# Kernel tuning notes

Hardware: AMD Instinct MI355X
Metric: run time of the kernel (lower is better)

## Reference

```python
"""Two layers of a hybrid autoregressive decoder trunk with parallel head groups (Hymba-style).

Each layer has three sandwich-normalised sub-layers:
  1. hybrid mixer: one combined input projection whose columns are partitioned among
     A) multi-scale causal pooling mixer (PoolFormer style, windows 2/4/8/16, 4 channel groups),
     B) Conformer convolution module (GLU -> causal depthwise conv width 31 -> LayerNorm -> swish -> pointwise),
     C) native sparse attention (compressed / gathered top-k selected / sliding-window branches, gated),
     outputs concatenated over head groups -> one output projection.
  2. cross-attention (4 heads) into 256 memory tokens.
  3. dense squared-ReLU MLP (hidden 4*D_MODEL).
A learned T5 relative-position bias table (32 buckets x 8 heads) shared by both layers is added to
all three NSA branches' logits.

Inputs:  x (BATCH, SEQ, D_MODEL), mem (BATCH, 256, D_MODEL), parameters stacked over DEPTH.
Output:  (BATCH, SEQ, D_MODEL) residual stream after DEPTH layers.
"""
import math
import jax, jax.numpy as jnp
from jax import lax
import numpy as np

D_MODEL = 1024
BATCH = 8
SEQ = 8192
DEPTH = 2

N_MEM = 256
D_MIX = D_MODEL
POOL_WIDTH = D_MIX // 4
POOL_WINDOWS = (2, 4, 8, 16)
POOL_GROUP = POOL_WIDTH // 4
CONV_WIDTH = D_MIX // 4
CONV_KSIZE = 31
NSA_WIDTH = D_MIX - POOL_WIDTH - CONV_WIDTH
HEAD_DIM = 64
N_HEADS = NSA_WIDTH // HEAD_DIM
N_KV = 2
Q_PER_KV = N_HEADS // N_KV
KV_WIDTH = N_KV * HEAD_DIM
CMP_LEN = 32
CMP_STRIDE = 16
CMP_HIDDEN = 256
SEL_BLOCK = 64
N_SELECT = 16
WINDOW = 512
Q_BLOCK = 128
N_BRANCH = 3
N_BUCKETS = 32
MAX_EXACT = 16
MAX_DISTANCE = 128
XA_HEADS = 4
XA_HEAD_DIM = D_MODEL // XA_HEADS
D_FF = 4 * D_MODEL
EPS = 1e-6
NEG_INF = -1e30
FORCE = 1e30
IN_SPLITS = (POOL_WIDTH, 2 * CONV_WIDTH, NSA_WIDTH, 6 * KV_WIDTH, N_HEADS * N_BRANCH)
D_IN = POOL_WIDTH + 2 * CONV_WIDTH + NSA_WIDTH + 6 * KV_WIDTH + N_HEADS * N_BRANCH


def rms_norm(x, g):
    xf = x.astype(jnp.float32)
    y = xf * lax.rsqrt(jnp.mean(xf * xf, axis=-1, keepdims=True) + EPS)
    return (y * g.astype(jnp.float32)).astype(x.dtype)


def layer_norm(x, g, b):
    xf = x.astype(jnp.float32)
    mu = jnp.mean(xf, axis=-1, keepdims=True)
    var = jnp.mean(jnp.square(xf - mu), axis=-1, keepdims=True)
    y = (xf - mu) * lax.rsqrt(var + EPS) * g.astype(jnp.float32) + b.astype(jnp.float32)
    return y.astype(x.dtype)


def masked_softmax(logits, mask):
    p = jax.nn.softmax(jnp.where(mask, logits, NEG_INF), axis=-1)
    return jnp.where(mask, p, 0.0)


def rel_bucket(dist):
    n = jnp.maximum(dist, 0)
    nf = jnp.maximum(n, 1).astype(jnp.float32)
    large = MAX_EXACT + (jnp.log(nf / MAX_EXACT) / math.log(MAX_DISTANCE / MAX_EXACT)
                         * (N_BUCKETS - MAX_EXACT)).astype(jnp.int32)
    return jnp.where(n < MAX_EXACT, n, jnp.minimum(large, N_BUCKETS - 1))


def pool_mixer(u, w, scale):
    S = u.shape[1]
    uf = u.astype(jnp.float32)
    csum = jnp.cumsum(uf, axis=1)
    t1 = jnp.arange(1, S + 1, dtype=jnp.float32)
    outs = []
    for g, win in enumerate(POOL_WINDOWS):
        sl = slice(g * POOL_GROUP, (g + 1) * POOL_GROUP)
        cg = csum[..., sl]
        prev = jnp.pad(cg, ((0, 0), (win, 0), (0, 0)))[:, :S]
        mean = (cg - prev) / jnp.minimum(t1, win)[None, :, None]
        outs.append((mean - uf[..., sl]).astype(u.dtype) @ w[g])
    return jnp.concatenate(outs, axis=-1) * scale


def conv_mixer(u, conv_w, conv_b, ln_g, ln_b, pw):
    a, gate = jnp.split(u, 2, axis=-1)
    h = a * jax.nn.sigmoid(gate)
    h = lax.conv_general_dilated(
        h, conv_w[:, None, :], window_strides=(1,), padding=[(CONV_KSIZE - 1, 0)],
        dimension_numbers=('NWC', 'WIO', 'NWC'), feature_group_count=CONV_WIDTH) + conv_b
    h = jax.nn.silu(layer_norm(h, ln_g, ln_b))
    return h @ pw


def compress(kv, pos, w1, w2):
    B, S = kv.shape[0], kv.shape[1]
    nc = (S - CMP_LEN) // CMP_STRIDE + 1
    idx = jnp.arange(nc)[:, None] * CMP_STRIDE + jnp.arange(CMP_LEN)[None, :]
    blocks = kv[:, idx] + pos[None, None, :, None, :]
    flat = blocks.transpose(0, 1, 3, 2, 4).reshape(B, nc, N_KV, CMP_LEN * HEAD_DIM)
    return jax.nn.gelu(flat @ w1) @ w2


def nsa_mixer(q, k_c, v_c, k_s, v_s, k_w, v_w, gates, rel_bias,
              ck_pos, ck_w1, ck_w2, cv_pos, cv_w1, cv_w2):
    B, S = q.shape[0], q.shape[1]
    q = q.reshape(B, S, N_KV, Q_PER_KV, HEAD_DIM) * HEAD_DIM ** -0.5
    gates = gates.reshape(B, S, N_KV, Q_PER_KV, N_BRANCH)
    kc = compress(k_c, ck_pos, ck_w1, ck_w2)
    vc = compress(v_c, cv_pos, cv_w1, cv_w2)
    nc = kc.shape[1]
    n_sel = S // SEL_BLOCK
    top = min(N_SELECT, n_sel)
    ks_blocks = k_s.reshape(B, n_sel, SEL_BLOCK, N_KV, HEAD_DIM).transpose(0, 3, 1, 2, 4)
    vs_blocks = v_s.reshape(B, n_sel, SEL_BLOCK, N_KV, HEAD_DIM).transpose(0, 3, 1, 2, 4)
    kw_pad = jnp.pad(k_w, ((0, 0), (WINDOW, 0), (0, 0), (0, 0)))
    vw_pad = jnp.pad(v_w, ((0, 0), (WINDOW, 0), (0, 0), (0, 0)))
    c_start = jnp.arange(nc) * CMP_STRIDE
    c_end = c_start + CMP_LEN - 1
    s_idx = jnp.arange(n_sel)
    s_start = s_idx * SEL_BLOCK
    overlap = ((c_start[:, None] < s_start[None, :] + SEL_BLOCK)
               & (c_start[:, None] + CMP_LEN > s_start[None, :])).astype(jnp.float32)
    bias_tab = rel_bias.astype(jnp.float32).reshape(N_BUCKETS, N_KV, Q_PER_KV)
    b_ix = jnp.arange(B)[:, None, None, None]
    g_ix = jnp.arange(N_KV)[None, None, :, None]

    def block(i):
        s0 = i * Q_BLOCK
        t = s0 + jnp.arange(Q_BLOCK)
        qb = lax.dynamic_slice_in_dim(q, s0, Q_BLOCK, axis=1)
        gb = lax.dynamic_slice_in_dim(gates, s0, Q_BLOCK, axis=1)
        dist_c = t[:, None] - c_end[None, :]
        lc = (jnp.einsum('bqgrd,bcgd->bqgrc', qb, kc).astype(jnp.float32)
              + bias_tab[rel_bucket(dist_c)].transpose(0, 2, 3, 1)[None])
        pc = masked_softmax(lc, (dist_c >= 0)[:, None, None, :])
        oc = jnp.einsum('bqgrc,bcgd->bqgrd', pc.astype(vc.dtype), vc)
        imp = jnp.einsum('bqgrc,cj->bqgj', pc, overlap)
        cur = t // SEL_BLOCK
        forced = ((s_idx[None, :] == 0) | (s_idx[None, :] == cur[:, None])
                  | (s_idx[None, :] == cur[:, None] - 1))
        causal_s = s_start[None, :] <= t[:, None]
        score = jnp.where(forced[None, :, None, :], FORCE,
                          jnp.where(causal_s[None, :, None, :], imp, NEG_INF))
        _, idx = lax.top_k(score, top)
        ks_g = ks_blocks[b_ix, g_ix, idx].reshape(B, Q_BLOCK, N_KV, top * SEL_BLOCK, HEAD_DIM)
        vs_g = vs_blocks[b_ix, g_ix, idx].reshape(B, Q_BLOCK, N_KV, top * SEL_BLOCK, HEAD_DIM)
        pos_s = (idx[..., None] * SEL_BLOCK + jnp.arange(SEL_BLOCK)).reshape(
            B, Q_BLOCK, N_KV, top * SEL_BLOCK)
        dist_s = t[None, :, None, None] - pos_s
        bias_s = bias_tab[rel_bucket(dist_s), g_ix].transpose(0, 1, 2, 4, 3)
        ls = jnp.einsum('bqgrd,bqgld->bqgrl', qb, ks_g).astype(jnp.float32) + bias_s
        ps = masked_softmax(ls, (dist_s >= 0)[:, :, :, None, :])
        osl = jnp.einsum('bqgrl,bqgld->bqgrd', ps.astype(vs_g.dtype), vs_g)
        kwb = lax.dynamic_slice_in_dim(kw_pad, s0, WINDOW + Q_BLOCK, axis=1)
        vwb = lax.dynamic_slice_in_dim(vw_pad, s0, WINDOW + Q_BLOCK, axis=1)
        pos_w = s0 - WINDOW + jnp.arange(WINDOW + Q_BLOCK)
        dist_w = t[:, None] - pos_w[None, :]
        mask_w = (dist_w >= 0) & (dist_w < WINDOW) & (pos_w[None, :] >= 0)
        lw = (jnp.einsum('bqgrd,bkgd->bqgrk', qb, kwb).astype(jnp.float32)
              + bias_tab[rel_bucket(dist_w)].transpose(0, 2, 3, 1)[None])
        pw = masked_softmax(lw, mask_w[:, None, None, :])
        ow = jnp.einsum('bqgrk,bkgd->bqgrd', pw.astype(vwb.dtype), vwb)
        return gb[..., 0:1] * oc + gb[..., 1:2] * osl + gb[..., 2:3] * ow

    out = lax.map(block, jnp.arange(S // Q_BLOCK))
    return out.transpose(1, 0, 2, 3, 4, 5).reshape(B, S, NSA_WIDTH)


def setup_inputs(seed: int = 0) -> dict:
    key = jax.random.key(seed)
    ks = jax.random.split(key, 40)
    f32 = jnp.float32
    L = DEPTH

    def nrm(k, shape, fan_in):
        return jax.random.normal(k, shape, f32) * fan_in ** -0.5

    def gain(k, shape):
        return 1.0 + 0.05 * jax.random.normal(k, shape, f32)

    def small(k, shape):
        return 0.02 * jax.random.normal(k, shape, f32)

    return {
        'x': jax.random.normal(ks[0], (BATCH, SEQ, D_MODEL), f32),
        'mem': jax.random.normal(ks[1], (BATCH, N_MEM, D_MODEL), f32),
        'rel_bias': 0.5 * jax.random.normal(ks[2], (N_BUCKETS, N_HEADS), f32),
        'mix_pre_g': gain(ks[3], (L, D_MODEL)),
        'mix_post_g': gain(ks[4], (L, D_MODEL)),
        'w_in': nrm(ks[5], (L, D_MODEL, D_IN), D_MODEL),
        'pool_w': nrm(ks[6], (L, len(POOL_WINDOWS), POOL_GROUP, POOL_GROUP), POOL_GROUP),
        'pool_scale': gain(ks[7], (L, POOL_WIDTH)),
        'conv_w': nrm(ks[8], (L, CONV_KSIZE, CONV_WIDTH), CONV_KSIZE),
        'conv_b': small(ks[9], (L, CONV_WIDTH)),
        'conv_ln_g': gain(ks[10], (L, CONV_WIDTH)),
        'conv_ln_b': small(ks[11], (L, CONV_WIDTH)),
        'conv_pw': nrm(ks[12], (L, CONV_WIDTH, CONV_WIDTH), CONV_WIDTH),
        'cmp_k_pos': small(ks[13], (L, CMP_LEN, HEAD_DIM)),
        'cmp_k_w1': nrm(ks[14], (L, CMP_LEN * HEAD_DIM, CMP_HIDDEN), CMP_LEN * HEAD_DIM),
        'cmp_k_w2': nrm(ks[15], (L, CMP_HIDDEN, HEAD_DIM), CMP_HIDDEN),
        'cmp_v_pos': small(ks[16], (L, CMP_LEN, HEAD_DIM)),
        'cmp_v_w1': nrm(ks[17], (L, CMP_LEN * HEAD_DIM, CMP_HIDDEN), CMP_LEN * HEAD_DIM),
        'cmp_v_w2': nrm(ks[18], (L, CMP_HIDDEN, HEAD_DIM), CMP_HIDDEN),
        'w_out': nrm(ks[19], (L, D_MIX, D_MODEL), D_MIX),
        'xa_pre_g': gain(ks[20], (L, D_MODEL)),
        'xa_post_g': gain(ks[21], (L, D_MODEL)),
        'mem_g': gain(ks[22], (L, D_MODEL)),
        'xa_wq': nrm(ks[23], (L, D_MODEL, D_MODEL), D_MODEL),
        'xa_wk': nrm(ks[24], (L, D_MODEL, D_MODEL), D_MODEL),
        'xa_wv': nrm(ks[25], (L, D_MODEL, D_MODEL), D_MODEL),
        'xa_wo': nrm(ks[26], (L, D_MODEL, D_MODEL), D_MODEL),
        'mlp_pre_g': gain(ks[27], (L, D_MODEL)),
        'mlp_post_g': gain(ks[28], (L, D_MODEL)),
        'mlp_w1': nrm(ks[29], (L, D_MODEL, D_FF), D_MODEL),
        'mlp_w2': nrm(ks[30], (L, D_FF, D_MODEL), D_FF),
    }


def reference(x, mem, rel_bias, mix_pre_g, mix_post_g, w_in, pool_w, pool_scale,
              conv_w, conv_b, conv_ln_g, conv_ln_b, conv_pw,
              cmp_k_pos, cmp_k_w1, cmp_k_w2, cmp_v_pos, cmp_v_w1, cmp_v_w2, w_out,
              xa_pre_g, xa_post_g, mem_g, xa_wq, xa_wk, xa_wv, xa_wo,
              mlp_pre_g, mlp_post_g, mlp_w1, mlp_w2):
    B, S = x.shape[0], x.shape[1]
    M = mem.shape[1]
    offsets = [int(o) for o in np.cumsum(IN_SPLITS)[:-1]]
    for l in range(DEPTH):
        h = rms_norm(x, mix_pre_g[l])
        proj = h @ w_in[l]
        u_pool, u_conv, q, kv, gate_logits = jnp.split(proj, offsets, axis=-1)
        k_c, v_c, k_s, v_s, k_w, v_w = [a.reshape(B, S, N_KV, HEAD_DIM)
                                        for a in jnp.split(kv, 6, axis=-1)]
        y_pool = pool_mixer(u_pool, pool_w[l], pool_scale[l])
        y_conv = conv_mixer(u_conv, conv_w[l], conv_b[l], conv_ln_g[l],
                            conv_ln_b[l], conv_pw[l])
        y_nsa = nsa_mixer(q, k_c, v_c, k_s, v_s, k_w, v_w, jax.nn.sigmoid(gate_logits), rel_bias,
                          cmp_k_pos[l], cmp_k_w1[l], cmp_k_w2[l],
                          cmp_v_pos[l], cmp_v_w1[l], cmp_v_w2[l])
        mix = jnp.concatenate([y_pool, y_conv, y_nsa], axis=-1) @ w_out[l]
        x = x + rms_norm(mix, mix_post_g[l])
        h = rms_norm(x, xa_pre_g[l])
        m = rms_norm(mem, mem_g[l])
        qx = (h @ xa_wq[l]).reshape(B, S, XA_HEADS, XA_HEAD_DIM) * XA_HEAD_DIM ** -0.5
        km = (m @ xa_wk[l]).reshape(B, M, XA_HEADS, XA_HEAD_DIM)
        vm = (m @ xa_wv[l]).reshape(B, M, XA_HEADS, XA_HEAD_DIM)
        p = jax.nn.softmax(jnp.einsum('bshd,bmhd->bhsm', qx, km).astype(jnp.float32), axis=-1)
        o = jnp.einsum('bhsm,bmhd->bshd', p.astype(vm.dtype), vm).reshape(B, S, D_MODEL)
        x = x + rms_norm(o @ xa_wo[l], xa_post_g[l])
        h = rms_norm(x, mlp_pre_g[l])
        y = jnp.square(jax.nn.relu(h @ mlp_w1[l])) @ mlp_w2[l]
        x = x + rms_norm(y, mlp_post_g[l])
    return x
```

## Files before the change

kernel.hip:

```cpp
#include <hip/hip_runtime.h>
#include <hip/hip_cooperative_groups.h>
#include <cstdio>
#include <cstdint>
#include <cmath>
namespace cg = cooperative_groups;

#define LAS __attribute__((address_space(3)))
typedef unsigned short bf16_t;
typedef short bf16x8 __attribute__((ext_vector_type(8)));
typedef short s16x4 __attribute__((ext_vector_type(4)));
typedef float f32x4 __attribute__((ext_vector_type(4)));
typedef float f32x2 __attribute__((ext_vector_type(2)));
typedef float f32x16 __attribute__((ext_vector_type(16)));
typedef unsigned u32x4 __attribute__((ext_vector_type(4)));
typedef unsigned u32x2 __attribute__((ext_vector_type(2)));

constexpr int NB = 8, SEQ = 8192, DM = 1024, MTOK = NB * SEQ, DINP = 2304, FF = 4096, NMEM = 256;
constexpr float LOG2E = 1.4426950408889634f;
constexpr float EPS = 1e-6f;
constexpr float NEGV = -1e30f;

constexpr size_t MiB = 1u << 20;
constexpr size_t WS_W = 1 * MiB, WS_WL = 40 * MiB;
constexpr size_t W_IN = 0, W_OUT = 5 * MiB, W_Q = 7 * MiB, W_O = 9 * MiB, W_1 = 11 * MiB, W_2 = 19 * MiB, W_K = 27 * MiB, W_V = 29 * MiB,
                 W_CK1 = 31 * MiB, W_CV1 = 32 * MiB, W_CK2 = 33 * MiB, W_CV2 = 33 * MiB + 128 * 1024, W_POOL = 33 * MiB + 256 * 1024,
                 W_CPW = 33 * MiB + 384 * 1024, W_CB1K = 33 * MiB + 512 * 1024, W_CB1V = 33 * MiB + 516 * 1024, W_MEMN = 34 * MiB;
constexpr size_t WS_KM = 82 * MiB, WS_VMT = 90 * MiB;
constexpr size_t WS_KCRAW = 100 * MiB, WS_VCRAW = 117 * MiB;
constexpr size_t WS_HIDK = 134 * MiB, WS_HIDV = 138 * MiB, WS_KC = 142 * MiB, WS_VC = 146 * MiB;
constexpr size_t WS_XN = 160 * MiB, WS_MIX = 288 * MiB, WS_BIG = 416 * MiB;
constexpr size_t WS_PROJ = WS_BIG, WS_CAT = 704 * MiB, WS_ACT = 832 * MiB, WS_HID = WS_BIG;
constexpr size_t WS_END = 928 * MiB;

constexpr int LDS_BYTES = 153600;
constexpr int MISC_OFF = 152576;
constexpr int XS_OFF = 131072;

__device__ __forceinline__ unsigned f2bf(float f) { unsigned u = __builtin_bit_cast(unsigned, f); return (u + 0x7fffu + ((u >> 16) & 1u)) >> 16; }
__device__ __forceinline__ unsigned pk2(float lo, float hi) { return f2bf(lo) | (f2bf(hi) << 16); }
__device__ __forceinline__ float bf2f(unsigned short b) { return __builtin_bit_cast(float, (unsigned)b << 16); }
__device__ __forceinline__ unsigned cvt_pk_bf16(float lo, float hi) { unsigned r; asm volatile("v_cvt_pk_bf16_f32 %0, %1, %2" : "=v"(r) : "v"(lo), "v"(hi)); return r; }
__device__ __forceinline__ float wave_sum(float v) {
#pragma unroll
    for (int o = 1; o < 64; o <<= 1) v += __shfl_xor(v, o);
    return v;
}
__device__ __forceinline__ float ex2(float x) { return __builtin_amdgcn_exp2f(x); }
__device__ __forceinline__ int opaque_tid() { int t = threadIdx.x; asm volatile("" : "+v"(t)); return t; }

namespace pg8 {
constexpr int BM = 256, BK = 64, HALF = 128, HTB = HALF * BK * 2, STAGE_BYTES = 8 * HTB, NXCD = 8, WGM = 8;
__host__ __device__ __forceinline__ int lds_byte(int r, int c) { const int st = (r >> 4) * 2 + (c >> 5), rr = r & 15, cc = c & 31, ob = rr * 64 + cc * 2; return st * 1024 + (ob ^ (((ob >> 9) & 1) << 5)); }
__host__ __device__ __forceinline__ void stage_rc(int b, int& R, int& C) { const int st = b / 1024, sb = b % 1024, swz = sb ^ (((sb >> 9) & 1) << 5); R = (st >> 1) * 16 + swz / 64; C = (st & 1) * 32 + (swz % 64) / 2; }
__host__ __device__ __forceinline__ int perm32(int rho) { const int n = rho >> 4, i = rho & 15; return 8 * (i >> 2) + 4 * n + (i & 3); }

struct Unit { int pm, pn; };
struct Gemm {
    const bf16_t* A; const bf16_t* Bt; int lda, ldb, K; size_t a_pn, b_pn, b_batch; int mtpb;
    __device__ __forceinline__ const char* a_ptr(const Unit& u) const { return (const char*)(A + (size_t)u.pm * BM * lda + (size_t)u.pn * a_pn); }
    __device__ __forceinline__ const char* b_ptr(const Unit& u) const { return (const char*)(Bt + (size_t)u.pn * b_pn + (size_t)(u.pm / mtpb) * b_batch); }
};
struct StaticOrder {
    int nM, nN, nwg, G, c;
    __device__ void init(int M, int N, int G_, int c_) { nM = M / BM; nN = N / BM; nwg = nM * nN; G = G_; c = c_; }
    __device__ bool next(int i, Unit& u) const {
        const long L = (long)i * G + c; if (L >= nwg) return false;
        int wgid = (int)L; { const int q = nwg / NXCD, r = nwg % NXCD, xcd = wgid % NXCD, off = wgid / NXCD; wgid = (xcd < r ? xcd * (q + 1) : r * (q + 1) + (xcd - r) * q) + off; }
        const int nig = WGM * nN, gid = wgid / nig, fm = gid * WGM, gsz = (nM - fm) < WGM ? (nM - fm) : WGM;
        u.pm = fm + ((wgid % nig) % gsz); u.pn = (wgid % nig) / gsz; return true;
    }
};

struct Epi {
    bf16_t* O; int ldc; const float* bias; int act; int sc_lo, sc_hi; float sc;
    __device__ __forceinline__ void operator()(f32x4 (&acc)[2][2][4][2], const Unit& u, int wr, int wc, int fr, int fq, LAS unsigned char* xs) const {
        const int row0 = u.pm * BM + wr * 64 + fr; const int col0 = u.pn * BM + wc * 32 + 8 * fq;
        const float s = (u.pn >= sc_lo && u.pn < sc_hi) ? sc : 1.f;
        if (act == 3) {
            LAS f32x2* XS = (LAS f32x2*)xs;
            float mloc[2][4];
#pragma unroll
            for (int ai = 0; ai < 2; ++ai)
#pragma unroll
                for (int m = 0; m < 4; ++m) {
                    float mx = NEGV;
#pragma unroll
                    for (int bj = 0; bj < 2; ++bj)
#pragma unroll
                        for (int n = 0; n < 2; ++n) { const f32x4 x = acc[ai][bj][m][n]; mx = fmaxf(mx, fmaxf(fmaxf(x[0], x[1]), fmaxf(x[2], x[3]))); }
                    mx = fmaxf(mx, __shfl_xor(mx, 16)); mx = fmaxf(mx, __shfl_xor(mx, 32));
                    float sm = 0.f;
#pragma unroll
                    for (int bj = 0; bj < 2; ++bj)
#pragma unroll
                        for (int n = 0; n < 2; ++n) { f32x4 x = acc[ai][bj][m][n]; x[0] = ex2(x[0] - mx); x[1] = ex2(x[1] - mx); x[2] = ex2(x[2] - mx); x[3] = ex2(x[3] - mx); acc[ai][bj][m][n] = x; sm += (x[0] + x[1]) + (x[2] + x[3]); }
                    sm += __shfl_xor(sm, 16); sm += __shfl_xor(sm, 32);
                    mloc[ai][m] = mx;
                    if (fq == 0) XS[(ai * HALF + wr * 64 + m * 16 + fr) * 4 + wc] = (f32x2){mx, sm};
                }
            asm volatile("s_waitcnt lgkmcnt(0)" ::: "memory"); __builtin_amdgcn_s_barrier(); asm volatile("" ::: "memory");
#pragma unroll
            for (int ai = 0; ai < 2; ++ai)
#pragma unroll
                for (int m = 0; m < 4; ++m) {
                    const int r = ai * HALF + wr * 64 + m * 16 + fr;
                    const f32x2 a = XS[r * 4 + 0], b = XS[r * 4 + 1], c = XS[r * 4 + 2], d = XS[r * 4 + 3];
                    const float mt = fmaxf(fmaxf(a.x, b.x), fmaxf(c.x, d.x));
                    const float l = a.y * ex2(a.x - mt) + b.y * ex2(b.x - mt) + c.y * ex2(c.x - mt) + d.y * ex2(d.x - mt);
                    const float f = ex2(mloc[ai][m] - mt) / l;
                    bf16_t* rowp = O + (size_t)(row0 + ai * HALF + m * 16) * ldc + col0;
#pragma unroll
                    for (int bj = 0; bj < 2; ++bj) { const f32x4 v0 = acc[ai][bj][m][0] * f, v1 = acc[ai][bj][m][1] * f;
                        u32x4 w; w.x = cvt_pk_bf16(v0[0], v0[1]); w.y = cvt_pk_bf16(v0[2], v0[3]); w.z = cvt_pk_bf16(v1[0], v1[1]); w.w = cvt_pk_bf16(v1[2], v1[3]);
                        *(u32x4*)(rowp + bj * HALF) = w; }
                }
            return;
        }
        f32x4 bv[2][2];
#pragma unroll
        for (int bj = 0; bj < 2; ++bj)
#pragma unroll
            for (int n = 0; n < 2; ++n) bv[bj][n] = bias ? *(const f32x4*)(bias + col0 + bj * HALF + 4 * n) : (f32x4){0.f, 0.f, 0.f, 0.f};
#pragma unroll
        for (int ai = 0; ai < 2; ++ai)
#pragma unroll
            for (int m = 0; m < 4; ++m) { bf16_t* rowp = O + (size_t)(row0 + ai * HALF + m * 16) * ldc + col0;
#pragma unroll
                for (int bj = 0; bj < 2; ++bj) { f32x4 v0 = acc[ai][bj][m][0] + bv[bj][0], v1 = acc[ai][bj][m][1] + bv[bj][1];
                    if (act == 1) {
#pragma unroll
                        for (int e = 0; e < 4; ++e) { float a = fmaxf(v0[e], 0.f), b = fmaxf(v1[e], 0.f); v0[e] = a * a; v1[e] = b * b; }
                    } else if (act == 2) {
#pragma unroll
                        for (int e = 0; e < 4; ++e) { float a = v0[e], b = v1[e];
                            float ua = 1.5957691216f * (a + 0.044715f * a * a * a), ub = 1.5957691216f * (b + 0.044715f * b * b * b);
                            v0[e] = a / (1.f + __expf(-ua)); v1[e] = b / (1.f + __expf(-ub)); }
                    }
                    v0 = v0 * s; v1 = v1 * s; u32x4 w; w.x = cvt_pk_bf16(v0[0], v0[1]); w.y = cvt_pk_bf16(v0[2], v0[3]); w.z = cvt_pk_bf16(v1[0], v1[1]); w.w = cvt_pk_bf16(v1[2], v1[3]);
                    *(u32x4*)(rowp + bj * HALF) = w; } }
    }
};

__device__ __forceinline__ void gemm_phase(LAS unsigned char* lds, const Gemm g, const StaticOrder& S, const Epi& E) {
    const int tid = opaque_tid(), wid = __builtin_amdgcn_readfirstlane(tid >> 6), lane = tid & 63, wr = wid >> 2, wc = wid & 3, fr = lane & 15, fq = lane >> 4;
    const int K = g.K, nt = K / BK;
    unsigned voffA[2], voffB[2];
#pragma unroll
    for (int i = 0; i < 2; ++i) { int R, C; stage_rc(tid * 16 + i * 8192, R, C); const int Rb = (R & ~31) + perm32(R & 31);
        voffA[i] = (unsigned)(R * g.lda + C) * 2u; voffB[i] = (unsigned)(Rb * g.ldb + C) * 2u; }
    const size_t kstep = (size_t)(BK * 2);
    const size_t hA = (size_t)HALF * g.lda * 2, hB = (size_t)HALF * g.ldb * 2;
    const unsigned ldsw = (unsigned)wid * 1024u;
    const int aoff = lds_byte(wr * 64 + fr, fq * 8), boff = lds_byte(wc * 32 + fr, fq * 8);
#define PG8_SA(b, h) (((b) * 2 + (h)) * HTB)
#define PG8_SB(b, h) ((4 + (b) * 2 + (h)) * HTB)
#define PG8_STAGE(bufoff, gbase, voff) do { _Pragma("unroll") for (int _i = 0; _i < 2; ++_i) \
        __builtin_amdgcn_global_load_lds((const unsigned*)((const char*)(gbase) + (voff)[_i]), (LAS unsigned*)(lds + (bufoff) + ldsw + _i * 8192), 16, 0, 0); } while (0)
#define PG8_LDA(dst, b, h) do { _Pragma("unroll") for (int m = 0; m < 4; ++m) _Pragma("unroll") for (int k = 0; k < 2; ++k) dst[m][k] = *(const LAS bf16x8*)(lds + PG8_SA(b, h) + aoff + m * 2048 + k * 1024); } while (0)
#define PG8_LDB(dst, b, h) do { _Pragma("unroll") for (int n = 0; n < 2; ++n) _Pragma("unroll") for (int k = 0; k < 2; ++k) dst[n][k] = *(const LAS bf16x8*)(lds + PG8_SB(b, h) + boff + n * 2048 + k * 1024); } while (0)
#define PG8_MMA(ai, bj, At, Bt) do { __builtin_amdgcn_s_setprio(1); _Pragma("unroll") for (int m = 0; m < 4; ++m) _Pragma("unroll") for (int n = 0; n < 2; ++n) _Pragma("unroll") for (int k = 0; k < 2; ++k) \
        acc[ai][bj][m][n] = __builtin_amdgcn_mfma_f32_16x16x32_bf16(Bt[n][k], At[m][k], acc[ai][bj][m][n], 0, 0, 0); __builtin_amdgcn_s_setprio(0); } while (0)
#define PG8_WAIT_V(n) asm volatile("s_waitcnt vmcnt(" #n ")" ::: "memory")
#define PG8_WAIT_L(n) asm volatile("s_waitcnt lgkmcnt(" #n ")" ::: "memory")
#define PG8_BAR __builtin_amdgcn_s_barrier()
#define PG8_SCHED __builtin_amdgcn_sched_barrier(0)
    Unit cur, nxt; int ui = 0;
    if (!S.next(0, cur)) return;
    f32x4 acc[2][2][4][2];
#pragma unroll
    for (int a = 0; a < 2; ++a)
#pragma unroll
        for (int b = 0; b < 2; ++b)
#pragma unroll
            for (int m = 0; m < 4; ++m)
#pragma unroll
                for (int n = 0; n < 2; ++n) acc[a][b][m][n] = (f32x4){0.f, 0.f, 0.f, 0.f};
    bf16x8 At[4][2], B0[2][2], B1[2][2];
    const char* cA = g.a_ptr(cur); const char* cB = g.b_ptr(cur);
    PG8_STAGE(PG8_SB(0, 0), cB, voffB); PG8_STAGE(PG8_SB(0, 1), cB + hB, voffB); PG8_STAGE(PG8_SA(0, 0), cA, voffA); PG8_STAGE(PG8_SA(0, 1), cA + hA, voffA);
    if (wr == 1) PG8_BAR;
    PG8_WAIT_V(2); PG8_BAR;
    PG8_STAGE(PG8_SB(1, 0), cB + kstep, voffB); PG8_STAGE(PG8_SA(1, 0), cA + kstep, voffA); PG8_STAGE(PG8_SB(1, 1), cB + hB + kstep, voffB);
    PG8_WAIT_V(6); PG8_BAR;
    for (;;) {
        const bool has_next = S.next(ui + 1, nxt);
        const char* nA = has_next ? g.a_ptr(nxt) : cA; const char* nB = has_next ? g.b_ptr(nxt) : cB;
        for (int t = 0; t < nt; t += 2) {
            const bool last = (t == nt - 2);
            const char* a1 = cA + (size_t)(t + 1) * kstep;
            const char* a2 = last ? nA : cA + (size_t)(t + 2) * kstep; const char* b2 = last ? nB : cB + (size_t)(t + 2) * kstep;
            const char* a3 = a2 + kstep; const char* b3 = b2 + kstep;
            PG8_LDB(B0, 0, 0); PG8_LDB(B1, 0, 1); PG8_SCHED; PG8_LDA(At, 0, 0); PG8_STAGE(PG8_SA(1, 1), a1 + hA, voffA);
            PG8_WAIT_V(8); PG8_WAIT_L(0); PG8_BAR; PG8_MMA(0, 0, At, B0); PG8_MMA(0, 1, At, B1); PG8_BAR; PG8_SCHED;
            PG8_LDA(At, 0, 1); PG8_STAGE(PG8_SB(0, 0), b2, voffB); PG8_STAGE(PG8_SB(0, 1), b2 + hB, voffB); PG8_STAGE(PG8_SA(0, 0), a2, voffA);
            PG8_WAIT_V(8); PG8_WAIT_L(0); PG8_BAR; PG8_MMA(1, 0, At, B0); PG8_MMA(1, 1, At, B1); PG8_BAR; PG8_SCHED;
            PG8_LDB(B0, 1, 0); PG8_LDB(B1, 1, 1); PG8_SCHED; PG8_LDA(At, 1, 0); PG8_STAGE(PG8_SA(0, 1), a2 + hA, voffA);
            PG8_WAIT_V(8); PG8_WAIT_L(0); PG8_BAR; PG8_MMA(0, 0, At, B0); PG8_MMA(0, 1, At, B1); PG8_BAR; PG8_SCHED;
            PG8_LDA(At, 1, 1); PG8_STAGE(PG8_SB(1, 0), b3, voffB); PG8_STAGE(PG8_SB(1, 1), b3 + hB, voffB); PG8_STAGE(PG8_SA(1, 0), a3, voffA);
            PG8_WAIT_V(8); PG8_WAIT_L(0); PG8_BAR; PG8_MMA(1, 0, At, B0); PG8_MMA(1, 1, At, B1); PG8_BAR; PG8_SCHED;
        }
        if (wr == 0) PG8_BAR;
        E(acc, cur, wr, wc, fr, fq, lds + XS_OFF);
        if (!has_next) break;
#pragma unroll
        for (int a = 0; a < 2; ++a)
#pragma unroll
            for (int b = 0; b < 2; ++b)
#pragma unroll
                for (int m = 0; m < 4; ++m)
#pragma unroll
                    for (int n = 0; n < 2; ++n) acc[a][b][m][n] = (f32x4){0.f, 0.f, 0.f, 0.f};
        cur = nxt; cA = nA; cB = nB; ++ui;
        if (wr == 1) PG8_BAR;
    }
    PG8_WAIT_V(0);
    PG8_BAR;
#undef PG8_SA
#undef PG8_SB
#undef PG8_STAGE
#undef PG8_LDA
#undef PG8_LDB
#undef PG8_MMA
#undef PG8_WAIT_V
#undef PG8_WAIT_L
#undef PG8_BAR
#undef PG8_SCHED
}
}

struct Params {
    const float* in[31];
    float* out;
    unsigned char* ws;
    int ph_lo, ph_hi;
};
enum { I_X = 0, I_MEM, I_RELB, I_MIXPRE, I_MIXPOST, I_WIN, I_POOLW, I_POOLS, I_CONVW, I_CONVB, I_CLNG, I_CLNB, I_CPW, I_CKPOS, I_CKW1, I_CKW2,
       I_CVPOS, I_CVW1, I_CVW2, I_WOUT, I_XAPRE, I_XAPOST, I_MEMG, I_WQ, I_WK, I_WV, I_WO, I_MLPPRE, I_MLPPOST, I_W1, I_W2 };

__device__ __forceinline__ void tr_item(const float* W, int K, int N, int Npad, bf16_t* WT, LAS float* scr, int item, int lane) {
    const int nblk = Npad / 32, kb = item / nblk, nb = item % nblk, k0 = 64 * kb, n0 = 32 * nb;
    const int nn = n0 + (lane & 31);
#pragma unroll 8
    for (int i = 0; i < 32; ++i) { const int kk = 2 * i + (lane >> 5); scr[kk * 33 + (lane & 31)] = (nn < N) ? W[(size_t)(k0 + kk) * N + nn] : 0.f; }
    asm volatile("s_waitcnt lgkmcnt(0)" ::: "memory");
    const int c = lane & 7;
#pragma unroll
    for (int j = 0; j < 4; ++j) { const int n = (lane >> 3) + 8 * j; const LAS float* s = scr + (8 * c) * 33 + n;
        u32x4 o; o.x = pk2(s[0 * 33], s[1 * 33]); o.y = pk2(s[2 * 33], s[3 * 33]); o.z = pk2(s[4 * 33], s[5 * 33]); o.w = pk2(s[6 * 33], s[7 * 33]);
        *(u32x4*)(WT + (size_t)(n0 + n) * K + k0 + 8 * c) = o; }
    asm volatile("s_waitcnt lgkmcnt(0)" ::: "memory");
}
__device__ __forceinline__ void rms_row_to_bf16(const float* xrow, const float* g, bf16_t* orow, int lane) {
    const f32x4* xr = (const f32x4*)xrow + lane; const f32x4* gr = (const f32x4*)g + lane;
    f32x4 v[4]; float s = 0.f;
#pragma unroll
    for (int j = 0; j < 4; ++j) { v[j] = xr[64 * j]; s += (v[j].x * v[j].x + v[j].y * v[j].y) + (v[j].z * v[j].z + v[j].w * v[j].w); }
    const float rstd = 1.f / sqrtf(wave_sum(s) * (1.f / DM) + EPS);
    u32x2* o8 = (u32x2*)orow + lane;
#pragma unroll
    for (int j = 0; j < 4; ++j) { const f32x4 gg = gr[64 * j]; u32x2 w; w.x = pk2(v[j].x * rstd * gg.x, v[j].y * rstd * gg.y); w.y = pk2(v[j].z * rstd * gg.z, v[j].w * rstd * gg.w); o8[64 * j] = w; }
}

__device__ __forceinline__ void prologue_phase(const Params& p, LAS unsigned char* lds, int vcu, int G) {
    const int tid = opaque_tid(), lane = tid & 63, wave = tid >> 6;
    LAS float* scr = (LAS float*)(lds + wave * 16384);
    const int gw = vcu * 8 + wave, NGW = G * 8;
    unsigned char* ws = p.ws;
    constexpr int I_IN = 16 * 72, I_SQ = 16 * 32, I_1 = 16 * 128, I_2 = 64 * 32, I_C1 = 32 * 8, I_C2 = 4 * 8, I_PW = 4 * 8;
    constexpr int PER_L = I_IN + 5 * I_SQ + I_1 + I_2 + 2 * I_C1 + 2 * I_C2 + I_PW;
    for (int it = gw; it < 2 * PER_L; it += NGW) {
        const int l = it / PER_L; int r = it % PER_L; unsigned char* wl = ws + WS_W + (size_t)l * WS_WL;
        if (r < I_IN) { tr_item(p.in[I_WIN] + (size_t)l * DM * 2072, DM, 2072, DINP, (bf16_t*)(wl + W_IN), scr, r, lane); continue; } r -= I_IN;
        if (r < I_SQ) { tr_item(p.in[I_WOUT] + (size_t)l * DM * DM, DM, DM, DM, (bf16_t*)(wl + W_OUT), scr, r, lane); continue; } r -= I_SQ;
        if (r < I_SQ) { tr_item(p.in[I_WQ] + (size_t)l * DM * DM, DM, DM, DM, (bf16_t*)(wl + W_Q), scr, r, lane); continue; } r -= I_SQ;
        if (r < I_SQ) { tr_item(p.in[I_WO] + (size_t)l * DM * DM, DM, DM, DM, (bf16_t*)(wl + W_O), scr, r, lane); continue; } r -= I_SQ;
        if (r < I_SQ) { tr_item(p.in[I_WK] + (size_t)l * DM * DM, DM, DM, DM, (bf16_t*)(wl + W_K), scr, r, lane); continue; } r -= I_SQ;
        if (r < I_SQ) { tr_item(p.in[I_WV] + (size_t)l * DM * DM, DM, DM, DM, (bf16_t*)(wl + W_V), scr, r, lane); continue; } r -= I_SQ;
        if (r < I_1) { tr_item(p.in[I_W1] + (size_t)l * DM * FF, DM, FF, FF, (bf16_t*)(wl + W_1), scr, r, lane); continue; } r -= I_1;
        if (r < I_2) { tr_item(p.in[I_W2] + (size_t)l * FF * DM, FF, DM, DM, (bf16_t*)(wl + W_2), scr, r, lane); continue; } r -= I_2;
        if (r < I_C1) { tr_item(p.in[I_CKW1] + (size_t)l * 2048 * 256, 2048, 256, 256, (bf16_t*)(wl + W_CK1), scr, r, lane); continue; } r -= I_C1;
        if (r < I_C1) { tr_item(p.in[I_CVW1] + (size_t)l * 2048 * 256, 2048, 256, 256, (bf16_t*)(wl + W_CV1), scr, r, lane); continue; } r -= I_C1;
        if (r < I_C2) { tr_item(p.in[I_CKW2] + (size_t)l * 256 * 64, 256, 64, 256, (bf16_t*)(wl + W_CK2), scr, r, lane); continue; } r -= I_C2;
        if (r < I_C2) { tr_item(p.in[I_CVW2] + (size_t)l * 256 * 64, 256, 64, 256, (bf16_t*)(wl + W_CV2), scr, r, lane); continue; } r -= I_C2;
        tr_item(p.in[I_CPW] + (size_t)l * 256 * 256, 256, 256, 256, (bf16_t*)(wl + W_CPW), scr, r, lane);
    }
    for (int e = vcu * 512 + tid; e < 2 * 65536; e += G * 512) {
        const int l = e >> 16, n = (e >> 8) & 255, k = e & 255;
        float v = 0.f;
        if ((n >> 6) == (k >> 6)) v = p.in[I_POOLW][(size_t)l * 16384 + (n >> 6) * 4096 + (k & 63) * 64 + (n & 63)] * p.in[I_POOLS][l * 256 + n];
        ((bf16_t*)(ws + WS_W + (size_t)l * WS_WL + W_POOL))[n * 256 + k] = (bf16_t)f2bf(v);
    }
    for (int it = vcu; it < 16; it += G) {
        const int l = it >> 3, kv = (it >> 2) & 1, nc = it & 3;
        const float* pos = p.in[kv ? I_CVPOS : I_CKPOS] + (size_t)l * 2048;
        const float* w1 = p.in[kv ? I_CVW1 : I_CKW1] + (size_t)l * 2048 * 256;
        const int ks = tid >> 6, n = nc * 64 + (tid & 63);
        float a = 0.f;
        for (int k = ks * 256; k < ks * 256 + 256; ++k) a += pos[k] * w1[(size_t)k * 256 + n];
        LAS float* red = (LAS float*)(lds + 131072);
        red[ks * 64 + (tid & 63)] = a;
        __syncthreads();
        if (tid < 64) { float s = 0.f;
#pragma unroll
            for (int q = 0; q < 8; ++q) s += red[q * 64 + tid];
            ((float*)(ws + WS_W + (size_t)l * WS_WL + (kv ? W_CB1V : W_CB1K)))[nc * 64 + tid] = s; }
        __syncthreads();
    }
    for (int m = gw; m < 2 * NB * NMEM; m += NGW) { const int l = m / (NB * NMEM), r = m % (NB * NMEM);
        rms_row_to_bf16(p.in[I_MEM] + (size_t)r * DM, p.in[I_MEMG] + l * DM, (bf16_t*)(ws + WS_W + (size_t)l * WS_WL + W_MEMN) + (size_t)r * DM, lane); }
    for (int m = gw; m < MTOK; m += NGW) rms_row_to_bf16(p.in[I_X] + (size_t)m * DM, p.in[I_MIXPRE], (bf16_t*)(ws + WS_XN) + (size_t)m * DM, lane);
}

__device__ __forceinline__ void rowwise_phase(const float* xsrc, float* xdst, const bf16_t* mix, const float* gpost, const float* gnext, bf16_t* xn, int vcu, int G) {
    const int tid = opaque_tid(), lane = tid & 63, wave = tid >> 6;
    const int gw = vcu * 8 + wave, NGW = G * 8;
    f32x4 xa[4]; u32x2 ma[4];
    if (gw < MTOK) {
#pragma unroll
        for (int j = 0; j < 4; ++j) { xa[j] = ((const f32x4*)(xsrc + (size_t)gw * DM))[lane + 64 * j]; ma[j] = ((const u32x2*)(mix + (size_t)gw * DM))[lane + 64 * j]; }
    }
    for (int m = gw; m < MTOK; m += NGW) {
        f32x4 xb[4]; u32x2 mb[4]; const int mn = m + NGW;
        if (mn < MTOK) {
#pragma unroll
            for (int j = 0; j < 4; ++j) { xb[j] = ((const f32x4*)(xsrc + (size_t)mn * DM))[lane + 64 * j]; mb[j] = ((const u32x2*)(mix + (size_t)mn * DM))[lane + 64 * j]; }
        } else {
#pragma unroll
            for (int j = 0; j < 4; ++j) { xb[j] = xa[j]; mb[j] = ma[j]; }
        }
        f32x4 y[4], x[4]; float s = 0.f;
#pragma unroll
        for (int j = 0; j < 4; ++j) { const u32x2 w = ma[j]; x[j] = xa[j];
            y[j].x = __builtin_bit_cast(float, w.x << 16); y[j].y = __builtin_bit_cast(float, w.x & 0xffff0000u); y[j].z = __builtin_bit_cast(float, w.y << 16); y[j].w = __builtin_bit_cast(float, w.y & 0xffff0000u);
            s += (y[j].x * y[j].x + y[j].y * y[j].y) + (y[j].z * y[j].z + y[j].w * y[j].w); }
        const float rstd = 1.f / sqrtf(wave_sum(s) * (1.f / DM) + EPS);
        float s2 = 0.f;
#pragma unroll
        for (int j = 0; j < 4; ++j) { const f32x4 gg = ((const f32x4*)gpost)[lane + 64 * j]; x[j] = x[j] + y[j] * rstd * gg;
            s2 += (x[j].x * x[j].x + x[j].y * x[j].y) + (x[j].z * x[j].z + x[j].w * x[j].w);
            ((f32x4*)(xdst + (size_t)m * DM))[lane + 64 * j] = x[j]; }
        if (gnext) {
            const float r2 = 1.f / sqrtf(wave_sum(s2) * (1.f / DM) + EPS);
            u32x2* o8 = (u32x2*)(xn + (size_t)m * DM) + lane;
#pragma unroll
            for (int j = 0; j < 4; ++j) { const f32x4 gg = ((const f32x4*)gnext)[lane + 64 * j]; u32x2 w; w.x = pk2(x[j].x * r2 * gg.x, x[j].y * r2 * gg.y); w.y = pk2(x[j].z * r2 * gg.z, x[j].w * r2 * gg.w); o8[64 * j] = w; }
        }
#pragma unroll
        for (int j = 0; j < 4; ++j) { xa[j] = xb[j]; ma[j] = mb[j]; }
    }
}

__device__ __forceinline__ void prep_phase(const Params& p, int l, LAS unsigned char* lds, int vcu, int G) {
    const int tid = opaque_tid(), lane = tid & 63, wave = tid >> 6;
    const bf16_t* PROJ = (const bf16_t*)(p.ws + WS_PROJ); bf16_t* ACT = (bf16_t*)(p.ws + WS_ACT);
    bf16_t* KCR = (bf16_t*)(p.ws + WS_KCRAW); bf16_t* VCR = (bf16_t*)(p.ws + WS_VCRAW);
    LAS bf16_t* hT = (LAS bf16_t*)lds;
    LAS float* cv = (LAS float*)(lds + 49152);
    const float* cw = p.in[I_CONVW] + (size_t)l * 31 * 256; const float* cb = p.in[I_CONVB] + l * 256;
    const float* lg = p.in[I_CLNG] + l * 256; const float* lb = p.in[I_CLNB] + l * 256;
    for (int u = vcu; u < MTOK / 64; u += G) {
        const int b = u >> 7, t0 = (u & 127) * 64; const size_t R0 = (size_t)b * SEQ + t0;
        for (int it = tid; it < 94 * 32; it += 512) { const int jr = it >> 5, ch = (it & 31) * 8; const int t = t0 - 30 + jr;
            u32x4 o = (u32x4){0u, 0u, 0u, 0u};
            if (t >= 0) { const bf16_t* rp = PROJ + ((size_t)b * SEQ + t) * DINP; const u32x4 a = *(const u32x4*)(rp + 256 + ch), gt = *(const u32x4*)(rp + 512 + ch);
#pragma unroll
                for (int e = 0; e < 4; ++e) { const unsigned aw = a[e], gw_ = gt[e];
                    const float a0 = __builtin_bit_cast(float, aw << 16), a1 = __builtin_bit_cast(float, aw & 0xffff0000u), g0 = __builtin_bit_cast(float, gw_ << 16), g1 = __builtin_bit_cast(float, gw_ & 0xffff0000u);
                    o[e] = pk2(a0 / (1.f + __expf(-g0)), a1 / (1.f + __expf(-g1))); } }
            *(LAS u32x4*)(hT + jr * 256 + ch) = o; }
        { const int c = tid & 255, half = tid >> 8; const int w = 2 << (c >> 6);
          const bf16_t* up = PROJ + (size_t)b * SEQ * DINP + c;
          float sum = 0.f; const int ts = t0 + half * 32;
          for (int d = 1; d < w; ++d) { const int t = ts - d; if (t >= 0) sum += bf2f(up[(size_t)t * DINP]); }
          for (int i = 0; i < 32; ++i) { const int t = ts + i; const float ut = bf2f(up[(size_t)t * DINP]); sum += ut;
              const int cnt = (t + 1 < w) ? (t + 1) : w; const float d = sum / (float)cnt - ut;
              ACT[((size_t)b * SEQ + t) * 512 + c] = (bf16_t)f2bf(d);
              const int tb = t - w + 1; if (tb >= 0) sum -= bf2f(up[(size_t)tb * DINP]); } }
        for (int it = tid; it < 64 * 32; it += 512) { const int i = it >> 5, cc = it & 31; const int which = cc >> 4, g = (cc >> 3) & 1, d8 = (cc & 7) * 8;
            const u32x4 v = *(const u32x4*)(PROJ + (R0 + i) * DINP + 1280 + cc * 8);
            bf16_t* dst = (which ? VCR : KCR) + (((size_t)(b * 2 + g) * SEQ + t0 + i) * 64 + d8); *(u32x4*)dst = v; }
        __syncthreads();
        { const int c = tid & 255, half = tid >> 8; float wv[31];
#pragma unroll
          for (int k = 0; k < 31; ++k) wv[k] = cw[k * 256 + c];
          const float bias = cb[c];
          for (int i = half * 32; i < half * 32 + 32; ++i) { float a = bias;
#pragma unroll
              for (int k = 0; k < 31; ++k) a += wv[k] * bf2f(hT[(i + k) * 256 + c]);
              cv[i * 256 + c] = a; } }
        __syncthreads();
        for (int i = wave * 8; i < wave * 8 + 8; ++i) { const f32x4 x = *(LAS f32x4*)(cv + i * 256 + lane * 4);
            const float mu = wave_sum((x.x + x.y) + (x.z + x.w)) * (1.f / 256.f);
            const f32x4 dd = x - mu; const float var = wave_sum((dd.x * dd.x + dd.y * dd.y) + (dd.z * dd.z + dd.w * dd.w)) * (1.f / 256.f);
            const float rs = 1.f / sqrtf(var + EPS); const f32x4 gg = *(const f32x4*)(lg + lane * 4), bb = *(const f32x4*)(lb + lane * 4);
            f32x4 y = dd * rs * gg + bb;
#pragma unroll
            for (int e = 0; e < 4; ++e) y[e] = y[e] / (1.f + __expf(-y[e]));
            u32x2 w; w.x = pk2(y.x, y.y); w.y = pk2(y.z, y.w);
            *(u32x2*)(ACT + (R0 + i) * 512 + 256 + lane * 4) = w; }
        __syncthreads();
    }
}

namespace nsa {
constexpr int KB0 = 0, VB0 = 24576, LUT_OFF = 49152, WSF_OFF = 51712, SEL_OFF = 52736, IMP_OFF = 53760, OST_OFF = 87040, IMP_PITCH = 129, LUT_PITCH = 132;
__device__ __forceinline__ int crow(int r, int hi) { return (r & 3) + 8 * (r >> 2) + 4 * hi; }
__device__ __forceinline__ int rel_bucket_dev(int n) {
    if (n < 16) return n;
    const float v = logf((float)n / 16.f) / 2.0794415416798357f * 16.f;
    const int b = 16 + (int)v; return b < 31 ? b : 31;
}
__device__ __forceinline__ s16x4 vtr(LAS const char* p) { return __builtin_bit_cast(s16x4, __builtin_amdgcn_ds_read_tr16_b64_v4i16((LAS s16x4*)p)); }

struct TileRegs { u32x4 k, v; };
__device__ __forceinline__ void gload(TileRegs& R, const bf16_t* Kg, const bf16_t* Vg, int pitch, int tile, int wid, int lane) {
    const char* kt = (const char*)(Kg + (size_t)tile * 64 * pitch); const char* vt = (const char*)(Vg + (size_t)tile * 64 * pitch);
    const unsigned ko = (unsigned)(lane * pitch + wid * 8) * 2u;
    const unsigned vo = (unsigned)((16 * (wid & 3) + (lane >> 2)) * pitch + (wid >> 2) * 32 + (lane & 3) * 8) * 2u;
    R.k = *(const u32x4*)(kt + ko);
    R.v = *(const u32x4*)(vt + vo);
}
__device__ __forceinline__ void lstore(const TileRegs& R, LAS unsigned char* lds, int buf, int wid, int lane) {
    *(LAS u32x4*)(lds + KB0 + buf * 8192 + wid * 1024 + lane * 16) = R.k;
    *(LAS u32x4*)(lds + VB0 + buf * 8192 + wid * 1024 + lane * 16) = R.v;
}

template <int BR>
__device__ __forceinline__ void tile_compute(LAS unsigned char* lds, int buf, const bf16x8 (&qr)[4], f32x16 (&o)[2], float& m, float& l, float linv,
                                             int Dbase, bool general, float farb, LAS const float* lutr, bool rowvalid, int tok, int mbase, float& carry, int lane, int wid) {
    const int r32 = lane & 31, hi = lane >> 5;
    constexpr int KS = (BR <= 1) ? 16 : 1;
    f32x16 p0 = {}, p1 = {};
    { LAS const char* kb = (LAS const char*)(lds + KB0 + buf * 8192 + hi * 1024 + r32 * 16);
#pragma unroll
      for (int d0 = 0; d0 < 4; ++d0) { const bf16x8 b0 = *(LAS const bf16x8*)(kb + d0 * 2048), b1 = *(LAS const bf16x8*)(kb + d0 * 2048 + 512);
          p0 = __builtin_amdgcn_mfma_f32_32x32x16_bf16(b0, qr[d0], p0, 0, 0, 0); p1 = __builtin_amdgcn_mfma_f32_32x32x16_bf16(b1, qr[d0], p1, 0, 0, 0); } }
    if (general) {
#pragma unroll
        for (int r = 0; r < 16; ++r) { const int kv = crow(r, hi); const int d0 = Dbase - KS * kv, d1 = d0 - KS * 32;
            bool v0 = d0 >= 0 && rowvalid, v1 = d1 >= 0 && rowvalid; if (BR == 3) { v0 = v0 && d0 < 512; v1 = v1 && d1 < 512; }
            const int i0 = d0 < 0 ? 0 : (d0 > 128 ? 128 : d0), i1 = d1 < 0 ? 0 : (d1 > 128 ? 128 : d1);
            p0[r] = v0 ? p0[r] + lutr[i0] : NEGV; p1[r] = v1 ? p1[r] + lutr[i1] : NEGV; }
    } else {
#pragma unroll
        for (int r = 0; r < 16; ++r) { p0[r] = rowvalid ? p0[r] + farb : NEGV; p1[r] = rowvalid ? p1[r] + farb : NEGV; }
    }
    if (BR == 1) {
#pragma unroll
        for (int r = 0; r < 16; ++r) { p0[r] = ex2(p0[r] - m) * linv; p1[r] = ex2(p1[r] - m) * linv; }
        LAS float* IMP = (LAS float*)(lds + IMP_OFF) + tok * IMP_PITCH;
        float px[4], py[4];
#pragma unroll
        for (int k = 0; k < 4; ++k) { px[k] = __shfl_xor(p0[4 * k + 3], 32); py[k] = __shfl_xor(p1[4 * k + 3], 32); }
#pragma unroll
        for (int k = 0; k < 4; ++k) {
            const float pv0 = hi ? px[k] : (k == 0 ? carry : px[k > 0 ? k - 1 : 0]);
            const float pv1 = hi ? py[k] : (k == 0 ? px[3] : py[k > 0 ? k - 1 : 0]);
            float g0 = (p0[4 * k] + p0[4 * k + 1]) + (p0[4 * k + 2] + p0[4 * k + 3]) + pv0;
            float g1 = (p1[4 * k] + p1[4 * k + 1]) + (p1[4 * k + 2] + p1[4 * k + 3]) + pv1;
            g0 += __shfl_xor(g0, 1); g0 += __shfl_xor(g0, 2); g1 += __shfl_xor(g1, 1); g1 += __shfl_xor(g1, 2);
            if ((r32 & 3) == 0) { const int mi = mbase + 2 * k + hi; IMP[mi] = g0; IMP[mi + 8] = g1; }
        }
        carry = py[3];
    } else {
        float mx = NEGV;
#pragma unroll
        for (int r = 0; r < 16; ++r) mx = fmaxf(mx, fmaxf(p0[r], p1[r]));
        mx = fmaxf(mx, __shfl_xor(mx, 32));
        const float mn = fmaxf(m, mx); const float alpha = ex2(m - mn); m = mn;
        float sm = 0.f;
#pragma unroll
        for (int r = 0; r < 16; ++r) { p0[r] = ex2(p0[r] - mn); p1[r] = ex2(p1[r] - mn); sm += p0[r] + p1[r]; }
        l = l * alpha + sm;
        if (BR >= 2) {
            if (__any(alpha != 1.f)) {
                LAS float* wsf = (LAS float*)(lds + WSF_OFF) + wid * 32;
                if (hi == 0) wsf[r32] = alpha;
                asm volatile("s_waitcnt lgkmcnt(0)" ::: "memory");
#pragma unroll
                for (int r = 0; r < 16; ++r) { const float a = wsf[crow(r, hi)]; o[0][r] *= a; o[1][r] *= a; }
                asm volatile("s_waitcnt lgkmcnt(0)" ::: "memory");
            }
        }
    }
    if (BR >= 1) {
        u32x4 pw[4];
        pw[0] = (u32x4){cvt_pk_bf16(p0[0], p0[1]), cvt_pk_bf16(p0[2], p0[3]), cvt_pk_bf16(p0[4], p0[5]), cvt_pk_bf16(p0[6], p0[7])};
        pw[1] = (u32x4){cvt_pk_bf16(p0[8], p0[9]), cvt_pk_bf16(p0[10], p0[11]), cvt_pk_bf16(p0[12], p0[13]), cvt_pk_bf16(p0[14], p0[15])};
        pw[2] = (u32x4){cvt_pk_bf16(p1[0], p1[1]), cvt_pk_bf16(p1[2], p1[3]), cvt_pk_bf16(p1[4], p1[5]), cvt_pk_bf16(p1[6], p1[7])};
        pw[3] = (u32x4){cvt_pk_bf16(p1[8], p1[9]), cvt_pk_bf16(p1[10], p1[11]), cvt_pk_bf16(p1[12], p1[13]), cvt_pk_bf16(p1[14], p1[15])};
        LAS const char* vp = (LAS const char*)(lds + VB0 + buf * 8192 + ((lane >> 4) & 1) * 32 + (lane & 3) * 8 + (4 * hi + ((lane & 15) >> 2)) * 64);
#pragma unroll
        for (int d0 = 0; d0 < 2; ++d0)
#pragma unroll
            for (int ks = 0; ks < 4; ++ks) { const s16x4 lo = vtr(vp + d0 * 4096 + ks * 1024), hh = vtr(vp + d0 * 4096 + ks * 1024 + 512);
                const bf16x8 vf = (bf16x8){lo[0], lo[1], lo[2], lo[3], hh[0], hh[1], hh[2], hh[3]};
                o[d0] = __builtin_amdgcn_mfma_f32_32x32x16_bf16(__builtin_bit_cast(bf16x8, pw[ks]), vf, o[d0], 0, 0, 0); }
    }
}

__device__ __forceinline__ void accum_branch(LAS unsigned char* lds, f32x16 (&o)[2], float fac, bool first, int lane, int wid) {
    const int r32 = lane & 31, hi = lane >> 5;
    LAS float* wsf = (LAS float*)(lds + WSF_OFF) + wid * 32;
    LAS float* st = (LAS float*)(lds + OST_OFF) + wid * 2048 + lane;
    if (hi == 0) wsf[r32] = fac;
    asm volatile("s_waitcnt lgkmcnt(0)" ::: "memory");
#pragma unroll
    for (int r = 0; r < 16; ++r) { const float a = wsf[crow(r, hi)];
        float v0 = o[0][r] * a, v1 = o[1][r] * a;
        if (!first) { v0 += st[(r * 2) * 64]; v1 += st[(r * 2 + 1) * 64]; }
        st[(r * 2) * 64] = v0; st[(r * 2 + 1) * 64] = v1; }
    asm volatile("s_waitcnt lgkmcnt(0)" ::: "memory");
}

__device__ __forceinline__ void qk_tile(LAS unsigned char* lds, int slot, const bf16x8 (&qr)[4], float ci, f32x16& p0, f32x16& p1, int r32, int hi) {
#pragma unroll
    for (int r = 0; r < 16; ++r) { p0[r] = ci; p1[r] = ci; }
    LAS const char* kb = (LAS const char*)(lds + KB0 + slot * 8192 + hi * 1024 + r32 * 16);
#pragma unroll
    for (int d0 = 0; d0 < 4; ++d0) { const bf16x8 b0 = *(LAS const bf16x8*)(kb + d0 * 2048), b1 = *(LAS const bf16x8*)(kb + d0 * 2048 + 512);
        p0 = __builtin_amdgcn_mfma_f32_32x32x16_bf16(b0, qr[d0], p0, 0, 0, 0); p1 = __builtin_amdgcn_mfma_f32_32x32x16_bf16(b1, qr[d0], p1, 0, 0, 0); }
}
__device__ __forceinline__ unsigned pkbf(float lo, float hi) { typedef __bf16 bf2 __attribute__((ext_vector_type(2))); f32x2 v = {lo, hi}; return __builtin_bit_cast(unsigned, __builtin_convertvector(v, bf2)); }
__device__ __forceinline__ void pv_tile(LAS unsigned char* lds, int slot, const f32x16& p0, const f32x16& p1, f32x16 (&o)[2], int lane, int hi) {
    u32x4 pw[4];
    pw[0] = (u32x4){pkbf(p0[0], p0[1]), pkbf(p0[2], p0[3]), pkbf(p0[4], p0[5]), pkbf(p0[6], p0[7])};
    pw[1] = (u32x4){pkbf(p0[8], p0[9]), pkbf(p0[10], p0[11]), pkbf(p0[12], p0[13]), pkbf(p0[14], p0[15])};
    pw[2] = (u32x4){pkbf(p1[0], p1[1]), pkbf(p1[2], p1[3]), pkbf(p1[4], p1[5]), pkbf(p1[6], p1[7])};
    pw[3] = (u32x4){pkbf(p1[8], p1[9]), pkbf(p1[10], p1[11]), pkbf(p1[12], p1[13]), pkbf(p1[14], p1[15])};
    LAS const char* vp = (LAS const char*)(lds + VB0 + slot * 8192 + ((lane >> 4) & 1) * 32 + (lane & 3) * 8 + (4 * hi + ((lane & 15) >> 2)) * 64);
    __builtin_amdgcn_sched_barrier(0);
#pragma unroll
    for (int d0 = 0; d0 < 2; ++d0) {
#pragma unroll
        for (int ks = 0; ks < 4; ++ks) { const s16x4 lo = vtr(vp + d0 * 4096 + ks * 1024), hh = vtr(vp + d0 * 4096 + ks * 1024 + 512);
            const bf16x8 vf = (bf16x8){lo[0], lo[1], lo[2], lo[3], hh[0], hh[1], hh[2], hh[3]};
            o[d0] = __builtin_amdgcn_mfma_f32_32x32x16_bf16(__builtin_bit_cast(bf16x8, pw[ks]), vf, o[d0], 0, 0, 0); }
        __builtin_amdgcn_sched_barrier(0);
    }
}
template <int BR>
__device__ __forceinline__ void pipe_step(LAS unsigned char* lds, int k, int n, int qt, int slot_c, int slot_n, bool act_c, bool& act_n,
                                          f32x16& sc0, f32x16& sc1, f32x16& sn0, f32x16& sn1, const bf16x8 (&qr)[4], f32x16 (&o)[2], float& mref, float& l,
                                          LAS const float* lutr, float farb, LAS const unsigned* selw, LAS float* wsf, int tok, int lane) {
    const int r32 = lane & 31, hi = lane >> 5;
    const int tile = qt - k;
    float ci = 0.f; act_n = false;
    if (k + 1 < n) {
        const int tn = tile - 1, dn = k + 1;
        const bool gen_n = dn <= 2 || (BR == 3 && dn >= 8);
        bool rv = true; if (BR == 2) rv = (selw[tn >> 5] >> (tn & 31)) & 1u;
        act_n = (BR == 3) || __any(rv);
        ci = (gen_n ? 0.f : (rv ? farb : NEGV)) - mref;
    }
    if (act_n) {
        bf16x8 kf[8];
        LAS const char* kb = (LAS const char*)(lds + KB0 + slot_n * 8192 + hi * 1024 + r32 * 16);
#pragma unroll
        for (int d0 = 0; d0 < 4; ++d0) { kf[2 * d0] = *(LAS const bf16x8*)(kb + d0 * 2048); kf[2 * d0 + 1] = *(LAS const bf16x8*)(kb + d0 * 2048 + 512); }
#pragma unroll
        for (int r = 0; r < 16; ++r) { sn0[r] = ci; sn1[r] = ci; }
        __builtin_amdgcn_sched_barrier(0);
#pragma unroll
        for (int i = 0; i < 8; ++i) {
            if (i & 1) sn1 = __builtin_amdgcn_mfma_f32_32x32x16_bf16(kf[i], qr[i >> 1], sn1, 0, 0, 0);
            else       sn0 = __builtin_amdgcn_mfma_f32_32x32x16_bf16(kf[i], qr[i >> 1], sn0, 0, 0, 0); }
    } else {
#pragma unroll
        for (int r = 0; r < 16; ++r) { sn0[r] = 0.f; sn1[r] = 0.f; }
    }
    if (act_c) {
        const bool gen = k <= 2 || (BR == 3 && k >= 8);
        if (gen) {
            bool rv = true; if (BR == 2) rv = (selw[tile >> 5] >> (tile & 31)) & 1u;
            const int Dbase = 64 * k + tok;
#pragma unroll
            for (int r = 0; r < 16; ++r) { const int kv = crow(r, hi); const int d0 = Dbase - kv, d1 = d0 - 32;
                bool v0 = d0 >= 0 && rv, v1 = d1 >= 0 && rv; if (BR == 3) { v0 = v0 && d0 < 512; v1 = v1 && d1 < 512; }
                const int i0 = d0 < 0 ? 0 : (d0 > 128 ? 128 : d0), i1 = d1 < 0 ? 0 : (d1 > 128 ? 128 : d1);
                sc0[r] = v0 ? sc0[r] + lutr[i0] : NEGV; sc1[r] = v1 ? sc1[r] + lutr[i1] : NEGV; }
        }
        LAS const char* vp = (LAS const char*)(lds + VB0 + slot_c * 8192 + ((lane >> 4) & 1) * 32 + (lane & 3) * 8 + (4 * hi + ((lane & 15) >> 2)) * 64);
        s16x4 va[4], vb[4];
#pragma unroll
        for (int ks = 0; ks < 4; ++ks) { va[ks] = vtr(vp + ks * 1024); vb[ks] = vtr(vp + ks * 1024 + 512); }
        float rm = fmaxf(fmaxf(sc0[0], sc0[1]), sc1[0]);
        { float rb = fmaxf(fmaxf(sc0[2], sc0[3]), sc1[1]); rm = fmaxf(fmaxf(rm, sc1[2]), sc1[3]);
#pragma unroll
          for (int r = 4; r < 16; r += 4) { rm = fmaxf(fmaxf(rm, sc0[r]), sc0[r + 1]); rb = fmaxf(fmaxf(rb, sc0[r + 2]), sc0[r + 3]); rm = fmaxf(fmaxf(rm, sc1[r]), sc1[r + 1]); rb = fmaxf(fmaxf(rb, sc1[r + 2]), sc1[r + 3]); }
          rm = fmaxf(rm, rb); }
        rm = fmaxf(rm, __shfl_xor(rm, 32));
        const bool need = (k == 0) || rm > 8.f;
        if (__any(need)) {
            const float dl = need ? rm : 0.f;
            mref += dl;
#pragma unroll
            for (int r = 0; r < 16; ++r) { sc0[r] -= dl; sc1[r] -= dl; }
            if (act_n) {
#pragma unroll
                for (int r = 0; r < 16; ++r) { sn0[r] -= dl; sn1[r] -= dl; }
            }
            const float alpha = ex2(-dl); l *= alpha;
            if (hi == 0) wsf[r32] = alpha;
            asm volatile("s_waitcnt lgkmcnt(0)" ::: "memory");
#pragma unroll
            for (int r = 0; r < 16; ++r) { const float a = wsf[crow(r, hi)]; o[0][r] *= a; o[1][r] *= a; }
            asm volatile("s_waitcnt lgkmcnt(0)" ::: "memory");
        }
        float sm0 = 0.f, sm1 = 0.f;
#pragma unroll
        for (int r = 0; r < 16; r += 2) { sc0[r] = ex2(sc0[r]); sc0[r + 1] = ex2(sc0[r + 1]); sc1[r] = ex2(sc1[r]); sc1[r + 1] = ex2(sc1[r + 1]); sm0 += sc0[r] + sc0[r + 1]; sm1 += sc1[r] + sc1[r + 1]; }
        l += sm0 + sm1;
        u32x4 pw[4];
        pw[0] = (u32x4){pkbf(sc0[0], sc0[1]), pkbf(sc0[2], sc0[3]), pkbf(sc0[4], sc0[5]), pkbf(sc0[6], sc0[7])};
        pw[1] = (u32x4){pkbf(sc0[8], sc0[9]), pkbf(sc0[10], sc0[11]), pkbf(sc0[12], sc0[13]), pkbf(sc0[14], sc0[15])};
        pw[2] = (u32x4){pkbf(sc1[0], sc1[1]), pkbf(sc1[2], sc1[3]), pkbf(sc1[4], sc1[5]), pkbf(sc1[6], sc1[7])};
        pw[3] = (u32x4){pkbf(sc1[8], sc1[9]), pkbf(sc1[10], sc1[11]), pkbf(sc1[12], sc1[13]), pkbf(sc1[14], sc1[15])};
        __builtin_amdgcn_sched_barrier(0);
        s16x4 vc[4], vd[4];
#pragma unroll
        for (int ks = 0; ks < 4; ++ks) { vc[ks] = vtr(vp + 4096 + ks * 1024); vd[ks] = vtr(vp + 4096 + ks * 1024 + 512); }
#pragma unroll
        for (int ks = 0; ks < 4; ++ks) { const bf16x8 vf = (bf16x8){va[ks][0], va[ks][1], va[ks][2], va[ks][3], vb[ks][0], vb[ks][1], vb[ks][2], vb[ks][3]};
            o[0] = __builtin_amdgcn_mfma_f32_32x32x16_bf16(__builtin_bit_cast(bf16x8, pw[ks]), vf, o[0], 0, 0, 0); }
        __builtin_amdgcn_sched_barrier(0);
#pragma unroll
        for (int ks = 0; ks < 4; ++ks) { const bf16x8 vf = (bf16x8){vc[ks][0], vc[ks][1], vc[ks][2], vc[ks][3], vd[ks][0], vd[ks][1], vd[ks][2], vd[ks][3]};
            o[1] = __builtin_amdgcn_mfma_f32_32x32x16_bf16(__builtin_bit_cast(bf16x8, pw[ks]), vf, o[1], 0, 0, 0); }
    }
}
template <int BR>
__device__ __forceinline__ void run_pipe(LAS unsigned char* lds, const bf16_t* Kg, const bf16_t* Vg, int n, const bf16x8 (&qr)[4], f32x16 (&o)[2], float& lout,
                                         int qt, int tok, int head, int lane, int wid) {
    const int r32 = lane & 31, hi = lane >> 5;
    LAS const float* lutr = (LAS const float*)(lds + LUT_OFF) + head * LUT_PITCH;
    const float farb = lutr[128];
    LAS const unsigned* selw = (LAS const unsigned*)(lds + SEL_OFF) + tok * 4;
    LAS float* wsf = (LAS float*)(lds + WSF_OFF) + wid * 32;
    TileRegs R;
    gload(R, Kg, Vg, DINP, qt, wid, lane); lstore(R, lds, 0, wid, lane);
    if (n > 1) { gload(R, Kg, Vg, DINP, qt - 1, wid, lane); lstore(R, lds, 1, wid, lane); }
    if (n > 2) gload(R, Kg, Vg, DINP, qt - 2, wid, lane);
    __syncthreads();
    float mref = 0.f, l = 0.f;
    f32x16 sa0, sa1, sb0, sb1;
    qk_tile(lds, 0, qr, 0.f, sa0, sa1, r32, hi);
    sb0 = sa0; sb1 = sa1;
    bool act_c = true; int slot_c = 0;
    for (int k = 0; k < n; k += 2) {
        bool act_n;
        int slot_n = slot_c == 2 ? 0 : slot_c + 1;
        pipe_step<BR>(lds, k, n, qt, slot_c, slot_n, act_c, act_n, sa0, sa1, sb0, sb1, qr, o, mref, l, lutr, farb, selw, wsf, tok, lane);
        if (k + 2 < n) lstore(R, lds, slot_n == 2 ? 0 : slot_n + 1, wid, lane);
        if (k + 3 < n) gload(R, Kg, Vg, DINP, qt - k - 3, wid, lane);
        __syncthreads();
        act_c = act_n; slot_c = slot_n;
        if (k + 1 >= n) break;
        slot_n = slot_c == 2 ? 0 : slot_c + 1;
        pipe_step<BR>(lds, k + 1, n, qt, slot_c, slot_n, act_c, act_n, sb0, sb1, sa0, sa1, qr, o, mref, l, lutr, farb, selw, wsf, tok, lane);
        if (k + 3 < n) lstore(R, lds, slot_n == 2 ? 0 : slot_n + 1, wid, lane);
        if (k + 4 < n) gload(R, Kg, Vg, DINP, qt - k - 4, wid, lane);
        __syncthreads();
        act_c = act_n; slot_c = slot_n;
    }
    lout = l;
}

template <int BR>
__device__ __forceinline__ void run_branch(LAS unsigned char* lds, const bf16_t* Kg, const bf16_t* Vg, int pitch, int first, int step, int n,
                                           const bf16x8 (&qr)[4], f32x16 (&o)[2], float& m, float& l, float linv,
                                           int t0, int qt, int tok, int head, int lane, int wid) {
    TileRegs R; float carry = 0.f;
    gload(R, Kg, Vg, pitch, first, wid, lane); lstore(R, lds, 0, wid, lane);
    __syncthreads();
    LAS const float* lutr = (LAS const float*)(lds + LUT_OFF) + head * LUT_PITCH;
    const float farb = lutr[128];
    LAS const unsigned* selw = (LAS const unsigned*)(lds + SEL_OFF) + tok * 4;
    for (int k = 0; k < n; ++k) {
        const int tile = first + k * step;
        if (k + 1 < n) gload(R, Kg, Vg, pitch, tile + step, wid, lane);
        int Dbase; bool general; bool rowvalid = true;
        if (BR <= 1) { Dbase = t0 + tok - 31 - 16 * 64 * tile; general = (t0 - 16 * (64 * tile + 63) - 31) < 128; }
        else { Dbase = 64 * (qt - tile) + tok; general = (qt - tile) <= 2 || (BR == 3 && (qt - tile) >= 8); }
        if (BR == 2) rowvalid = (selw[tile >> 5] >> (tile & 31)) & 1u;
        if (BR != 2 || __any(rowvalid))
            tile_compute<BR>(lds, k & 1, qr, o, m, l, linv, Dbase, general, farb, lutr, rowvalid, tok, tile * 16, carry, lane, wid);
        if (k + 1 < n) lstore(R, lds, (k + 1) & 1, wid, lane);
        __syncthreads();
    }
}

__device__ __forceinline__ void nsa_unit(const Params& p, int l, LAS unsigned char* lds, int b, int g, int qt) {
    const int tid = opaque_tid(), lane = tid & 63, wid = __builtin_amdgcn_readfirstlane(tid >> 6), r32 = lane & 31, hi = lane >> 5;
    const bf16_t* PROJ = (const bf16_t*)(p.ws + WS_PROJ);
    const bf16_t* KC = (const bf16_t*)(p.ws + WS_KC) + (size_t)(b * 2 + g) * 512 * 256;
    const bf16_t* VC = (const bf16_t*)(p.ws + WS_VC) + (size_t)(b * 2 + g) * 512 * 256;
    bf16_t* CAT = (bf16_t*)(p.ws + WS_CAT);
    const int t0 = qt * 64; const size_t R0 = (size_t)b * SEQ;
    const int q = wid * 32 + r32, tok = q >> 2, head = q & 3;
    { LAS float* lut = (LAS float*)(lds + LUT_OFF);
      for (int e = tid; e < 4 * 129; e += 512) { const int r = e / 129, d = e % 129; const int bk = d >= 128 ? 31 : rel_bucket_dev(d);
          lut[r * LUT_PITCH + d] = p.in[I_RELB][bk * 8 + g * 4 + r] * LOG2E; }
      if (tid < 256) ((LAS unsigned*)(lds + SEL_OFF))[tid] = 0u; }
    const bf16_t* qrow = PROJ + (R0 + t0 + tok) * DINP;
    bf16x8 qr[4];
#pragma unroll
    for (int d0 = 0; d0 < 4; ++d0) qr[d0] = *(const bf16x8*)(qrow + 768 + (g * 4 + head) * 64 + d0 * 16 + hi * 8);
    float gate[3];
#pragma unroll
    for (int br = 0; br < 3; ++br) gate[br] = 1.f / (1.f + __expf(-bf2f(qrow[2048 + (g * 4 + head) * 3 + br])));
    __syncthreads();
    f32x16 o[2];
    const int nct = (4 * qt + 3 + 63) / 64;
    float mc = NEGV, lc = 0.f;
    o[0] = f32x16{}; o[1] = f32x16{};
    run_branch<0>(lds, KC, VC, 256, 0, 1, nct, qr, o, mc, lc, 0.f, t0, qt, tok, head, lane, wid);
    lc += __shfl_xor(lc, 32);
    const float linvc = (mc > -1e29f && lc > 0.f) ? 1.f / lc : 0.f;
    { float md = 0.f, ld = 0.f; float mcc = mc;
      run_branch<1>(lds, KC, VC, 256, 0, 1, nct, qr, o, mcc, ld, linvc, t0, qt, tok, head, lane, wid); (void)md; }
    accum_branch(lds, o, gate[0], true, lane, wid);
    __syncthreads();
    { LAS float* G = (LAS float*)(lds + IMP_OFF); LAS unsigned* selw = (LAS unsigned*)(lds + SEL_OFF);
      const int i = tid >> 3, sub = tid & 7; const int cur = qt;
      if (cur < 16) { if (sub < 4) { unsigned ones = 0xffffffffu; asm volatile("" : "+v"(ones)); selw[i * 4 + sub] = ones; } }
      else {
          for (int mm = 0; mm < 16; ++mm) { const int j = sub + 8 * mm; if (j <= cur) { float sc;
              if (j == 0 || j == cur || j == cur - 1) G[i * IMP_PITCH + j] = 1e30f; } }
          __syncthreads();
          for (int mm = 0; mm < 16; ++mm) { const int j = sub + 8 * mm; if (j <= cur) { const float sj = G[i * IMP_PITCH + j]; int cnt = 0;
              for (int jj = 0; jj <= cur; ++jj) { const float s2 = G[i * IMP_PITCH + jj]; cnt += (s2 > sj || (s2 == sj && jj < j)) ? 1 : 0; }
              if (cnt < 16) atomicOr((unsigned*)&selw[i * 4 + (j >> 5)], 1u << (j & 31)); } }
      } }
    __syncthreads();
    { float ms = NEGV, ls = 0.f; o[0] = f32x16{}; o[1] = f32x16{};
      run_pipe<2>(lds, PROJ + R0 * DINP + 1536 + g * 64, PROJ + R0 * DINP + 1664 + g * 64, qt + 1, qr, o, ls, qt, tok, head, lane, wid); (void)ms;
      ls += __shfl_xor(ls, 32);
      accum_branch(lds, o, gate[1] / ls, false, lane, wid); }
    { float mw = NEGV, lw = 0.f; o[0] = f32x16{}; o[1] = f32x16{};
      const int nw = qt + 1 < 9 ? qt + 1 : 9;
      run_pipe<3>(lds, PROJ + R0 * DINP + 1792 + g * 64, PROJ + R0 * DINP + 1920 + g * 64, nw, qr, o, lw, qt, tok, head, lane, wid); (void)mw;
      lw += __shfl_xor(lw, 32);
      accum_branch(lds, o, gate[2] / lw, false, lane, wid); }
    { LAS const float* st = (LAS const float*)(lds + OST_OFF) + wid * 2048 + lane;
#pragma unroll
    for (int r = 0; r < 16; ++r) { const int qq = wid * 32 + crow(r, hi); const int tk = qq >> 2, hd = qq & 3;
        bf16_t* dst = CAT + (R0 + t0 + tk) * DM + 512 + (g * 4 + hd) * 64 + r32;
        dst[0] = (bf16_t)f2bf(st[(r * 2) * 64]); dst[32] = (bf16_t)f2bf(st[(r * 2 + 1) * 64]); } }
    __syncthreads();
}

__device__ __forceinline__ void nsa_phase(const Params& p, int l, LAS unsigned char* lds, int vcu, int G) {
    for (int v = vcu; v < 256; v += G) {
        const int bg = v >> 4, s = v & 15;
        for (int i = 0; i < 8; ++i) { const int qt = (i >> 1) * 32 + ((i & 1) ? 31 - s : s); nsa_unit(p, l, lds, bg >> 1, bg & 1, qt); }
    }
}
}


#define XB_TMO      128
#define XB_XCNT(j)  (256  + 64 * (j))
#define XB_XSUB(j)  (1280 + 64 * (j))
#define XB_XGEN(j)  (2304 + 64 * (j))
#define XB_TOP      3328
#define XB_TOPGEN   3392
#define XCD_BAR_WORDS 3456
#define XB_SPIN_CAP (1u << 22)
__device__ __forceinline__ unsigned xb_ld(unsigned* p)              { return __hip_atomic_load(p, __ATOMIC_RELAXED, __HIP_MEMORY_SCOPE_AGENT); }
__device__ __forceinline__ unsigned xb_add(unsigned* p, unsigned v) { return __hip_atomic_fetch_add(p, v, __ATOMIC_RELAXED, __HIP_MEMORY_SCOPE_AGENT); }
__device__ __forceinline__ unsigned xb_xcc_id() { return (unsigned)__builtin_amdgcn_s_getreg((3 << 11) | 20) & 0xFu; }
#define XB_SPIN(cond, bar) do { unsigned _sp = 0; while (cond) { __builtin_amdgcn_s_sleep(1); \
    if ((++_sp & 255u) == 0u) { if (xb_ld(&(bar)[XB_TMO])) break; if (_sp > XB_SPIN_CAP) { atomicAdd(&(bar)[XB_TMO], 1u); break; } } } } while (0)
struct XcdBarrier { unsigned* bar; unsigned x; volatile LAS unsigned* st; };
__device__ __forceinline__ XcdBarrier xcd_barrier_post(unsigned* bar, volatile LAS unsigned* st) {
    XcdBarrier b; b.bar = bar; b.x = xb_xcc_id(); b.st = st;
    if (threadIdx.x == 0) (void)xb_add(&bar[XB_XCNT(b.x)], 1u);
    return b;
}
__device__ __forceinline__ void xcd_barrier_complete(unsigned* bar, unsigned x, unsigned& nloc, unsigned& nx) {
    const unsigned G = gridDim.x * gridDim.y * gridDim.z;
    unsigned sum, cnt, mine, sp = 0u;
    for (;;) {
        sum = 0u; cnt = 0u; mine = 0u;
#pragma unroll
        for (unsigned j = 0; j < 16; ++j) { const unsigned c = xb_ld(&bar[XB_XCNT(j)]); sum += c; cnt += (c > 0u) ? 1u : 0u; mine = (j == x) ? c : mine; }
        if (sum == G) break;
        __builtin_amdgcn_s_sleep(1);
        if ((++sp & 255u) == 0u) { if (xb_ld(&bar[XB_TMO])) break; if (sp > XB_SPIN_CAP) { atomicAdd(&bar[XB_TMO], 1u); break; } }
    }
    nloc = mine > 0u ? mine : 1u; nx = cnt > 0u ? cnt : 1u;
}
__device__ __forceinline__ void xcd_barrier(const XcdBarrier& b) {
    asm volatile("s_waitcnt vmcnt(0)" ::: "memory");
    __syncthreads();
    if (threadIdx.x == 0) {
        unsigned* bar = b.bar;
        __builtin_amdgcn_s_waitcnt(0);
        unsigned nloc = b.st[0], nx = b.st[1];
        if (nloc == 0u) { xcd_barrier_complete(bar, b.x, nloc, nx); b.st[0] = nloc; b.st[1] = nx; }
        const unsigned old = xb_add(&bar[XB_XSUB(b.x)], 1u);
        const unsigned gen = old / nloc;
        if (old + 1u == (gen + 1u) * nloc) {
            __builtin_amdgcn_fence(__ATOMIC_RELEASE, "agent");
            asm volatile("s_waitcnt vmcnt(0)" ::: "memory");
            const unsigned og = xb_add(&bar[XB_TOP], 1u);
            const unsigned tg = og / nx;
            if (og + 1u == (tg + 1u) * nx) xb_add(&bar[XB_TOPGEN], 1u);
            else XB_SPIN(xb_ld(&bar[XB_TOPGEN]) == tg, bar);
            __builtin_amdgcn_fence(__ATOMIC_ACQUIRE, "agent");
            xb_add(&bar[XB_XGEN(b.x)], 1u);
            asm volatile("s_waitcnt vmcnt(0)" ::: "memory");
        } else {
            XB_SPIN(xb_ld(&bar[XB_XGEN(b.x)]) == gen, bar);
            __builtin_amdgcn_fence(__ATOMIC_ACQUIRE, "agent");
            asm volatile("s_waitcnt vmcnt(0)" ::: "memory");
        }
    }
    __syncthreads();
}

__global__ void __launch_bounds__(512) hybrid_fwd(Params p) {
    extern __shared__ __attribute__((aligned(16))) unsigned char lds_raw[];
    LAS unsigned char* lds = (LAS unsigned char*)lds_raw;
    cg::grid_group grid = cg::this_grid();
    const int G = gridDim.x, bx = blockIdx.x;
    const int vcu = (G % 8 == 0) ? (bx % 8) * (G / 8) + bx / 8 : bx;
    unsigned char* ws = p.ws;
    volatile LAS unsigned* misc = (volatile LAS unsigned*)(lds + MISC_OFF);
    if (threadIdx.x < 2) misc[threadIdx.x] = 0u;
    __syncthreads();
    const XcdBarrier xbar = xcd_barrier_post((unsigned*)ws, misc);
    for (int ph = p.ph_lo; ph < p.ph_hi; ++ph) {
        if (ph == 0) prologue_phase(p, lds, vcu, G);
        else {
            const int l = (ph - 1) / 15, k = (ph - 1) % 15 + 1;
            unsigned char* wl = ws + WS_W + (size_t)l * WS_WL;
            int njobs = 0;
            if (k == 1) njobs = (l == 0) ? 5 : 1; else if (k == 3) njobs = 4; else if (k == 4) njobs = 2;
            else if (k == 6 || k == 8 || k == 9 || k == 10 || k == 11 || k == 13 || k == 14) njobs = 1;
#ifndef PROBE_MASK
#define PROBE_MASK 0
#endif
            const int nrep = ((PROBE_MASK >> k) & 1) ? 2 : 1;
            for (int rep = 0; rep < nrep; ++rep) {
            for (int job = 0; job < njobs; ++job) {
                pg8::Gemm g; pg8::Epi E; int M = MTOK, N = DM, c0 = 0;
                g.a_pn = 0; g.b_batch = 0; g.mtpb = 1 << 30; g.lda = DM; g.ldb = DM; g.K = DM;
                E.bias = nullptr; E.act = 0; E.sc_lo = 0; E.sc_hi = 0; E.sc = 1.f; E.ldc = DM;
                if (k == 1 && job == 0) { g.A = (const bf16_t*)(ws + WS_XN); g.Bt = (const bf16_t*)(wl + W_IN); N = DINP; E.O = (bf16_t*)(ws + WS_PROJ); E.ldc = DINP; E.sc_lo = 3; E.sc_hi = 5; E.sc = 0.125f * LOG2E; }
                else if (k == 1) { const int ll = (job - 1) >> 1; unsigned char* w2 = ws + WS_W + (size_t)ll * WS_WL;
                    if ((job - 1) & 1) { g.A = (const bf16_t*)(w2 + W_V); g.Bt = (const bf16_t*)(w2 + W_MEMN); M = DM; N = NB * NMEM; E.O = (bf16_t*)(ws + WS_VMT + (size_t)ll * 4 * MiB); E.ldc = NB * NMEM; }
                    else { g.A = (const bf16_t*)(w2 + W_MEMN); g.Bt = (const bf16_t*)(w2 + W_K); M = NB * NMEM; N = DM; E.O = (bf16_t*)(ws + WS_KM + (size_t)ll * 4 * MiB); }
                    c0 = 32 * (job - 1); }
                else if (k == 3 && job < 2) { g.A = (const bf16_t*)(ws + (job ? WS_VCRAW : WS_KCRAW)); g.lda = 1024; g.K = 2048; g.Bt = (const bf16_t*)(wl + (job ? W_CV1 : W_CK1)); g.ldb = 2048;
                    M = 8192; N = 256; E.O = (bf16_t*)(ws + (job ? WS_HIDV : WS_HIDK)); E.ldc = 256; E.act = 2; E.bias = (const float*)(wl + (job ? W_CB1V : W_CB1K)); c0 = job * 32; }
                else if (k == 3) { g.A = (const bf16_t*)(ws + WS_ACT) + (job == 3 ? 256 : 0); g.lda = 512; g.K = 256; g.Bt = (const bf16_t*)(wl + (job == 3 ? W_CPW : W_POOL)); g.ldb = 256;
                    N = 256; E.O = (bf16_t*)(ws + WS_CAT) + (job == 3 ? 256 : 0); c0 = 64; }
                else if (k == 4) { g.A = (const bf16_t*)(ws + (job ? WS_HIDV : WS_HIDK)); g.lda = 256; g.K = 256; g.Bt = (const bf16_t*)(wl + (job ? W_CV2 : W_CK2)); g.ldb = 256;
                    M = 8192; N = 256; E.O = (bf16_t*)(ws + (job ? WS_VC : WS_KC)); E.ldc = 256; c0 = job * 32; }
                else if (k == 6) { g.A = (const bf16_t*)(ws + WS_CAT); g.Bt = (const bf16_t*)(wl + W_OUT); E.O = (bf16_t*)(ws + WS_MIX); }
                else if (k == 8) { g.A = (const bf16_t*)(ws + WS_XN); g.Bt = (const bf16_t*)(wl + W_Q); E.O = (bf16_t*)(ws + WS_CAT); E.sc_lo = 0; E.sc_hi = 4; E.sc = 0.0625f * LOG2E; }
                else if (k == 9) { g.A = (const bf16_t*)(ws + WS_CAT); g.a_pn = 256; g.K = 256; g.Bt = (const bf16_t*)(ws + WS_KM + (size_t)l * 4 * MiB); g.b_pn = 256; g.b_batch = (size_t)NMEM * DM; g.mtpb = 32;
                    E.O = (bf16_t*)(ws + WS_PROJ); E.act = 3; }
                else if (k == 10) { g.A = (const bf16_t*)(ws + WS_PROJ); g.a_pn = 256; g.K = 256; g.Bt = (const bf16_t*)(ws + WS_VMT + (size_t)l * 4 * MiB); g.ldb = NB * NMEM; g.b_pn = (size_t)256 * NB * NMEM; g.b_batch = 256; g.mtpb = 32;
                    E.O = (bf16_t*)(ws + WS_CAT); }
                else if (k == 11) { g.A = (const bf16_t*)(ws + WS_CAT); g.Bt = (const bf16_t*)(wl + W_O); E.O = (bf16_t*)(ws + WS_MIX); }
                else if (k == 13) { g.A = (const bf16_t*)(ws + WS_XN); g.Bt = (const bf16_t*)(wl + W_1); N = FF; E.O = (bf16_t*)(ws + WS_HID); E.ldc = FF; E.act = 1; }
                else { g.A = (const bf16_t*)(ws + WS_HID); g.lda = FF; g.K = FF; g.Bt = (const bf16_t*)(wl + W_2); g.ldb = FF; E.O = (bf16_t*)(ws + WS_MIX); }
                if (!(k == 9 || k == 10)) g.b_pn = (size_t)256 * g.ldb;
                pg8::StaticOrder S; S.init(M, N, G, (bx - c0 + 4 * G) % G);
                pg8::gemm_phase(lds, g, S, E);
            }
            if (k == 2) prep_phase(p, l, lds, vcu, G);
            else if (k == 5) nsa::nsa_phase(p, l, lds, vcu, G);
            }
            if (0) {}
            else if (k == 7) rowwise_phase(l == 0 ? p.in[I_X] : p.out, p.out, (const bf16_t*)(ws + WS_MIX), p.in[I_MIXPOST] + l * DM, p.in[I_XAPRE] + l * DM, (bf16_t*)(ws + WS_XN), vcu, G);
            else if (k == 12) rowwise_phase(p.out, p.out, (const bf16_t*)(ws + WS_MIX), p.in[I_XAPOST] + l * DM, p.in[I_MLPPRE] + l * DM, (bf16_t*)(ws + WS_XN), vcu, G);
            else if (k == 15) rowwise_phase(p.out, p.out, (const bf16_t*)(ws + WS_MIX), p.in[I_MLPPOST] + l * DM, l == 0 ? p.in[I_MIXPRE] + DM : nullptr, (bf16_t*)(ws + WS_XN), vcu, G);
        }
        if (ph + 1 < p.ph_hi) { if (ph == 0) grid.sync(); else xcd_barrier(xbar); }
    }
}

extern "C" void kernel_launch(void* const* d_in, const int* in_sizes, int n_in, void* d_out, int out_size, void* d_ws, size_t ws_size, hipStream_t stream) {
    static int grid = 0;
    if (grid == 0) {
        if (n_in != 31 || ws_size < WS_END) { fprintf(stderr, "kernel_launch: unexpected inputs (n_in %d, ws %zu)\n", n_in, ws_size); grid = -1; return; }
        int dev = 0, cus = 0, per_cu = 0;
        hipGetDevice(&dev); hipDeviceGetAttribute(&cus, hipDeviceAttributeMultiprocessorCount, dev);
        hipFuncSetAttribute((const void*)hybrid_fwd, hipFuncAttributeMaxDynamicSharedMemorySize, LDS_BYTES);
        hipOccupancyMaxActiveBlocksPerMultiprocessor(&per_cu, (const void*)hybrid_fwd, 512, LDS_BYTES);
        (void)hipGetLastError();
        if (per_cu < 1) fprintf(stderr, "kernel_launch: occupancy query says %d blocks per CU\n", per_cu);
        grid = cus;
    }
    if (grid < 0) return;
    Params p{};
    for (int i = 0; i < 31; ++i) p.in[i] = (const float*)d_in[i];
    p.out = (float*)d_out; p.ws = (unsigned char*)d_ws; p.ph_lo = 0; p.ph_hi = 31;
    void* args[] = {&p};
    (void)hipMemsetAsync(d_ws, 0, 16384, stream);
    hipError_t e = hipLaunchCooperativeKernel((const void*)hybrid_fwd, dim3(grid), dim3(512), args, LDS_BYTES, stream);
    if (e != hipSuccess) fprintf(stderr, "cooperative launch failed: %s (grid %d)\n", hipGetErrorString(e), grid);
}
```

Measured before the change: 8.182 ms.

## Fuse residual+RMSNorm into GEMM epilogues and precompose cross-attention weights

Removes the separate rowwise residual/RMSNorm phases. The output-projection GEMM epilogues now add the residual and compute per-row sum-of-squares across column tiles, using atomic counters and a spin-wait. The next norm's rstd is applied as a per-row scale in the consuming GEMM's epilogue. Cross-attention key and value weights are precomposed with Wq and Wo (Wq·Km^T, Vm·Wo), which removes the separate q-projection and output-projection GEMMs. Also switches reductions to ds_swizzle/permlane32_swap, vectorizes weight transposes, and drops several phase barriers. These changes add inter-workgroup spin-waits, whose correctness depends on counter ordering, plus larger LDS use.

Result: faster. 6.660 ms (-18.6%).

```diff
diff --git a/kernel.hip b/kernel.hip
--- a/kernel.hip
+++ b/kernel.hip
@@ -30,9 +30,13 @@
 constexpr size_t WS_HIDK = 134 * MiB, WS_HIDV = 138 * MiB, WS_KC = 142 * MiB, WS_VC = 146 * MiB;
 constexpr size_t WS_XN = 160 * MiB, WS_MIX = 288 * MiB, WS_BIG = 416 * MiB;
 constexpr size_t WS_PROJ = WS_BIG, WS_CAT = 704 * MiB, WS_ACT = 832 * MiB, WS_HID = WS_BIG;
+constexpr size_t WS_WQK = 288 * MiB  , WS_VWO = 320 * MiB  ;
+constexpr size_t WS_XRES = 160 * MiB  , WS_RSTD = 154 * MiB  ;
+constexpr size_t WS_XB1 = 150 * MiB, WS_XB2 = 152 * MiB;
+constexpr size_t CTL_CNT1 = 65536, CTL_CNT2 = 131072, CTL_ZERO = 262144;
 constexpr size_t WS_END = 928 * MiB;
 
-constexpr int LDS_BYTES = 153600;
+constexpr int LDS_BYTES = 163840;
 constexpr int MISC_OFF = 152576;
 constexpr int XS_OFF = 131072;
 
@@ -40,13 +44,24 @@
 __device__ __forceinline__ unsigned pk2(float lo, float hi) { return f2bf(lo) | (f2bf(hi) << 16); }
 __device__ __forceinline__ float bf2f(unsigned short b) { return __builtin_bit_cast(float, (unsigned)b << 16); }
 __device__ __forceinline__ unsigned cvt_pk_bf16(float lo, float hi) { unsigned r; asm volatile("v_cvt_pk_bf16_f32 %0, %1, %2" : "=v"(r) : "v"(lo), "v"(hi)); return r; }
+template <int K> __device__ __forceinline__ float shx(float v) { return __builtin_bit_cast(float, __builtin_amdgcn_ds_swizzle(__builtin_bit_cast(int, v), (K << 10) | 0x1f)); }
+template <int K> __device__ __forceinline__ int shxi(int v) { return __builtin_amdgcn_ds_swizzle(v, (K << 10) | 0x1f); }
+__device__ __forceinline__ float sum32(float v) { const unsigned u = __builtin_bit_cast(unsigned, v); auto rr = __builtin_amdgcn_permlane32_swap(u, u, false, false); return __builtin_bit_cast(float, (unsigned)rr[0]) + __builtin_bit_cast(float, (unsigned)rr[1]); }
+__device__ __forceinline__ float max32(float v) { const unsigned u = __builtin_bit_cast(unsigned, v); auto rr = __builtin_amdgcn_permlane32_swap(u, u, false, false); return fmaxf(__builtin_bit_cast(float, (unsigned)rr[0]), __builtin_bit_cast(float, (unsigned)rr[1])); }
+__device__ __forceinline__ float xch32(float v, int hi) { const unsigned u = __builtin_bit_cast(unsigned, v); auto rr = __builtin_amdgcn_permlane32_swap(u, u, false, false); return __builtin_bit_cast(float, (unsigned)(hi ? rr[0] : rr[1])); }
 __device__ __forceinline__ float wave_sum(float v) {
-#pragma unroll
-    for (int o = 1; o < 64; o <<= 1) v += __shfl_xor(v, o);
-    return v;
+    v += shx<1>(v); v += shx<2>(v); v += shx<4>(v); v += shx<8>(v); v += shx<16>(v);
+    return sum32(v);
 }
 __device__ __forceinline__ float ex2(float x) { return __builtin_amdgcn_exp2f(x); }
-__device__ __forceinline__ int opaque_tid() { int t = threadIdx.x; asm volatile("" : "+v"(t)); return t; }
+constexpr int TKT_OFF = 152576 + 16;
+__device__ __forceinline__ int opaque_tid() {
+    extern __shared__ __attribute__((aligned(16))) unsigned char lds_tk_[];
+    const unsigned hw = (unsigned)__builtin_amdgcn_s_getreg((5 << 11) | 4) & 63u;
+    const unsigned w = ((volatile LAS unsigned*)((LAS unsigned char*)lds_tk_ + TKT_OFF))[hw];
+    int lane; asm volatile("v_mbcnt_lo_u32_b32 %0, -1, 0\n\tv_mbcnt_hi_u32_b32 %0, -1, %0" : "=v"(lane));
+    return (int)(__builtin_amdgcn_readfirstlane(w) * 64u) + lane;
+}
 
 namespace pg8 {
 constexpr int BM = 256, BK = 64, HALF = 128, HTB = HALF * BK * 2, STAGE_BYTES = 8 * HTB, NXCD = 8, WGM = 8;
@@ -71,44 +86,136 @@
     }
 };
 
+__device__ __forceinline__ void panel_ss(const f32x4 (&v)[2][2][4][2], const Unit& u, int wr, int wc, int fr, int fq, LAS unsigned char* xs,
+                                         float* xbuf, unsigned* cnt, unsigned want, float (&rstd)[2][4], float* rstd_out) {
+    const int tid = opaque_tid(), wid = tid >> 6, lane = tid & 63;
+    LAS float* P = (LAS float*)xs;
+    LAS float* S = (LAS float*)(xs + 4096);
+#pragma unroll
+    for (int ai = 0; ai < 2; ++ai)
+#pragma unroll
+        for (int m = 0; m < 4; ++m) {
+            float q = 0.f;
+#pragma unroll
+            for (int bj = 0; bj < 2; ++bj)
+#pragma unroll
+                for (int n = 0; n < 2; ++n) { const f32x4 x = v[ai][bj][m][n]; q += (x[0] * x[0] + x[1] * x[1]) + (x[2] * x[2] + x[3] * x[3]); }
+            q += shx<16>(q); q = sum32(q);
+            if (fq == 0) P[(ai * HALF + wr * 64 + m * 16 + fr) * 4 + wc] = q;
+        }
+    asm volatile("s_waitcnt lgkmcnt(0)" ::: "memory"); __builtin_amdgcn_s_barrier(); asm volatile("" ::: "memory");
+    const int row = wid * 32 + (lane & 31);
+    if (lane < 32) {
+        const float tot = (P[row * 4 + 0] + P[row * 4 + 1]) + (P[row * 4 + 2] + P[row * 4 + 3]);
+        __hip_atomic_store(xbuf + ((size_t)(u.pm * BM + row) * 4 + u.pn), tot, __ATOMIC_RELAXED, __HIP_MEMORY_SCOPE_AGENT);
+    }
+    if (want == 0u) return;
+    asm volatile("s_waitcnt vmcnt(0)" ::: "memory");
+    if (lane == 0) __hip_atomic_fetch_add(cnt + 64 * u.pm, 1u, __ATOMIC_RELAXED, __HIP_MEMORY_SCOPE_AGENT);
+    if (wid == 0) {
+        for (unsigned spin = 0; spin < (1u << 22); ++spin) {
+            if ((unsigned)__builtin_amdgcn_readfirstlane(__hip_atomic_load(cnt + 64 * u.pm, __ATOMIC_RELAXED, __HIP_MEMORY_SCOPE_AGENT)) >= want) break;
+            __builtin_amdgcn_s_sleep(0);
+        }
+        __builtin_amdgcn_fence(__ATOMIC_ACQUIRE, "agent");
+    }
+    asm volatile("s_waitcnt vmcnt(0) lgkmcnt(0)" ::: "memory"); __builtin_amdgcn_s_barrier(); asm volatile("" ::: "memory");
+    if (lane < 32) {
+        const float* slot = xbuf + (size_t)(u.pm * BM + row) * 4; float t = 0.f;
+#pragma unroll
+        for (int k = 0; k < 4; ++k) t += __hip_atomic_load(slot + k, __ATOMIC_RELAXED, __HIP_MEMORY_SCOPE_AGENT);
+        const float rsv = 1.0f / sqrtf(t * (1.f / 1024.f) + EPS); S[row] = rsv;
+        if (rstd_out && u.pn == 0) rstd_out[u.pm * BM + row] = rsv;
+    }
+    asm volatile("s_waitcnt vmcnt(0) lgkmcnt(0)" ::: "memory"); __builtin_amdgcn_s_barrier(); asm volatile("" ::: "memory");
+#pragma unroll
+    for (int ai = 0; ai < 2; ++ai)
+#pragma unroll
+        for (int m = 0; m < 4; ++m) rstd[ai][m] = S[ai * HALF + wr * 64 + m * 16 + fr];
+    asm volatile("s_waitcnt lgkmcnt(0)" ::: "memory");
+}
+
 struct Epi {
-    bf16_t* O; int ldc; const float* bias; int act; int sc_lo, sc_hi; float sc;
-    __device__ __forceinline__ void operator()(f32x4 (&acc)[2][2][4][2], const Unit& u, int wr, int wc, int fr, int fq, LAS unsigned char* xs) const {
-        const int row0 = u.pm * BM + wr * 64 + fr; const int col0 = u.pn * BM + wc * 32 + 8 * fq;
+    bf16_t* O; int ldc; unsigned o_pm, o_pn; const float* bias; int act; int sc_lo, sc_hi; float sc;
+    const bf16_t* xres; bf16_t* xres_out; float* xout_f32; const float* gpost; float* rstd_out; const float* rscale; float* xb1; float* xb2; unsigned* cnt1; unsigned* cnt2; unsigned want;
+    template <int MODE>
+    __device__ __forceinline__ void run(f32x4 (&acc)[2][2][4][2], const Unit& u, int wr, int wc, int fr_in, int fq_in, LAS unsigned char* xs) const {
+        int fr = fr_in, fq = fq_in; asm volatile("" : "+v"(fr), "+v"(fq));
+        const int row0_ = u.pm * BM + wr * 64 + fr; const int col0_ = u.pn * BM + wc * 32 + 8 * fq;
         const float s = (u.pn >= sc_lo && u.pn < sc_hi) ? sc : 1.f;
-        if (act == 3) {
+        if (MODE == 1) {
+            int row0 = row0_, col0 = col0_; asm volatile("" : "+v"(row0), "+v"(col0));
+            float rs[2][4];
+            u32x4 xh[2][2];
+#pragma unroll
+            for (int gi = 0; gi < 2; ++gi) { const size_t off = (size_t)(row0 + gi * 16) * 1024 + col0;
+#pragma unroll
+                for (int bj = 0; bj < 2; ++bj) xh[gi][bj] = *(const u32x4*)(xres + off + bj * HALF); }
+            panel_ss(acc, u, wr, wc, fr, fq, xs, xb1, cnt1, want, rs, nullptr);
+            f32x4 gp[2][2];
+#pragma unroll
+            for (int bj = 0; bj < 2; ++bj)
+#pragma unroll
+                for (int n = 0; n < 2; ++n) gp[bj][n] = *(const f32x4*)(gpost + col0 + bj * HALF + 4 * n);
+#pragma unroll
+            for (int gi = 0; gi < 8; ++gi) { const int ai = gi >> 2, m = gi & 3;
+                const size_t off = (size_t)(row0 + ai * HALF + m * 16) * 1024 + col0; const float r1 = rs[ai][m];
+                u32x4 hcur[2]; hcur[0] = xh[gi & 1][0]; hcur[1] = xh[gi & 1][1];
+                if (gi + 2 < 8) { const int a2 = (gi + 2) >> 2, m2 = (gi + 2) & 3; const size_t off2 = (size_t)(row0 + a2 * HALF + m2 * 16) * 1024 + col0;
+#pragma unroll
+                    for (int bj = 0; bj < 2; ++bj) xh[gi & 1][bj] = *(const u32x4*)(xres + off2 + bj * HALF); }
+#pragma unroll
+                for (int bj = 0; bj < 2; ++bj) { const u32x4 h = hcur[bj];
+                    f32x4 xv0, xv1;
+                    xv0[0] = __builtin_bit_cast(float, h.x << 16); xv0[1] = __builtin_bit_cast(float, h.x & 0xffff0000u); xv0[2] = __builtin_bit_cast(float, h.y << 16); xv0[3] = __builtin_bit_cast(float, h.y & 0xffff0000u);
+                    xv1[0] = __builtin_bit_cast(float, h.z << 16); xv1[1] = __builtin_bit_cast(float, h.z & 0xffff0000u); xv1[2] = __builtin_bit_cast(float, h.w << 16); xv1[3] = __builtin_bit_cast(float, h.w & 0xffff0000u);
+                    const f32x4 a0 = xv0 + acc[ai][bj][m][0] * r1 * gp[bj][0], a1 = xv1 + acc[ai][bj][m][1] * r1 * gp[bj][1];
+                    if (xout_f32) { *(f32x4*)(xout_f32 + off + bj * HALF) = a0; *(f32x4*)(xout_f32 + off + bj * HALF + 4) = a1; acc[ai][bj][m][0] = a0; acc[ai][bj][m][1] = a1; }
+                    else { u32x4 w; w.x = cvt_pk_bf16(a0[0], a0[1]); w.y = cvt_pk_bf16(a0[2], a0[3]); w.z = cvt_pk_bf16(a1[0], a1[1]); w.w = cvt_pk_bf16(a1[2], a1[3]);
+                        *(u32x4*)(xres_out + off + bj * HALF) = w;
+                        f32x4 b0, b1; b0[0] = __builtin_bit_cast(float, w.x << 16); b0[1] = __builtin_bit_cast(float, w.x & 0xffff0000u); b0[2] = __builtin_bit_cast(float, w.y << 16); b0[3] = __builtin_bit_cast(float, w.y & 0xffff0000u);
+                        b1[0] = __builtin_bit_cast(float, w.z << 16); b1[1] = __builtin_bit_cast(float, w.z & 0xffff0000u); b1[2] = __builtin_bit_cast(float, w.w << 16); b1[3] = __builtin_bit_cast(float, w.w & 0xffff0000u);
+                        acc[ai][bj][m][0] = b0; acc[ai][bj][m][1] = b1; } }
+                asm volatile("" : "+v"(acc[ai][0][m][0]), "+v"(acc[ai][0][m][1]), "+v"(acc[ai][1][m][0]), "+v"(acc[ai][1][m][1]));
+                asm volatile("" ::: "memory"); }
+            if (rstd_out) panel_ss(acc, u, wr, wc, fr, fq, xs, xb2, cnt2, 0u, rs, nullptr);
+            return;
+        }
+        const int row0 = row0_, col0 = col0_;
+        if (MODE == 2) {
+            int fr_o = fr; asm volatile("" : "+v"(fr_o));
             LAS f32x2* XS = (LAS f32x2*)xs;
             float mloc[2][4];
 #pragma unroll
             for (int ai = 0; ai < 2; ++ai)
 #pragma unroll
                 for (int m = 0; m < 4; ++m) {
-                    float mx = NEGV;
+                    float mx = NEGV; float rsc = s; if (rscale) { const f32x4 pr = *(const f32x4*)(rscale + 4 * (size_t)(row0 + ai * HALF + m * 16)); rsc *= 1.0f / sqrtf(((pr[0] + pr[1]) + (pr[2] + pr[3])) * (1.f / 1024.f) + EPS); }
 #pragma unroll
                     for (int bj = 0; bj < 2; ++bj)
 #pragma unroll
-                        for (int n = 0; n < 2; ++n) { const f32x4 x = acc[ai][bj][m][n]; mx = fmaxf(mx, fmaxf(fmaxf(x[0], x[1]), fmaxf(x[2], x[3]))); }
-                    mx = fmaxf(mx, __shfl_xor(mx, 16)); mx = fmaxf(mx, __shfl_xor(mx, 32));
+                        for (int n = 0; n < 2; ++n) { const f32x4 x = acc[ai][bj][m][n] * rsc; acc[ai][bj][m][n] = x; mx = fmaxf(mx, fmaxf(fmaxf(x[0], x[1]), fmaxf(x[2], x[3]))); }
+                    mx = fmaxf(mx, shx<16>(mx)); mx = max32(mx);
                     float sm = 0.f;
 #pragma unroll
                     for (int bj = 0; bj < 2; ++bj)
 #pragma unroll
                         for (int n = 0; n < 2; ++n) { f32x4 x = acc[ai][bj][m][n]; x[0] = ex2(x[0] - mx); x[1] = ex2(x[1] - mx); x[2] = ex2(x[2] - mx); x[3] = ex2(x[3] - mx); acc[ai][bj][m][n] = x; sm += (x[0] + x[1]) + (x[2] + x[3]); }
-                    sm += __shfl_xor(sm, 16); sm += __shfl_xor(sm, 32);
+                    sm += shx<16>(sm); sm = sum32(sm);
                     mloc[ai][m] = mx;
-                    if (fq == 0) XS[(ai * HALF + wr * 64 + m * 16 + fr) * 4 + wc] = (f32x2){mx, sm};
+                    if (fq == 0) XS[(ai * HALF + wr * 64 + m * 16 + fr_o) * 4 + wc] = (f32x2){mx, sm};
                 }
             asm volatile("s_waitcnt lgkmcnt(0)" ::: "memory"); __builtin_amdgcn_s_barrier(); asm volatile("" ::: "memory");
 #pragma unroll
             for (int ai = 0; ai < 2; ++ai)
 #pragma unroll
                 for (int m = 0; m < 4; ++m) {
-                    const int r = ai * HALF + wr * 64 + m * 16 + fr;
+                    const int r = ai * HALF + wr * 64 + m * 16 + fr_o;
                     const f32x2 a = XS[r * 4 + 0], b = XS[r * 4 + 1], c = XS[r * 4 + 2], d = XS[r * 4 + 3];
                     const float mt = fmaxf(fmaxf(a.x, b.x), fmaxf(c.x, d.x));
                     const float l = a.y * ex2(a.x - mt) + b.y * ex2(b.x - mt) + c.y * ex2(c.x - mt) + d.y * ex2(d.x - mt);
                     const float f = ex2(mloc[ai][m] - mt) / l;
-                    bf16_t* rowp = O + (size_t)(row0 + ai * HALF + m * 16) * ldc + col0;
+                    bf16_t* rowp = O + (size_t)u.pm * o_pm + (size_t)u.pn * o_pn + (size_t)(wr * 64 + fr + ai * HALF + m * 16) * ldc + wc * 32 + 8 * fq;
 #pragma unroll
                     for (int bj = 0; bj < 2; ++bj) { const f32x4 v0 = acc[ai][bj][m][0] * f, v1 = acc[ai][bj][m][1] * f;
                         u32x4 w; w.x = cvt_pk_bf16(v0[0], v0[1]); w.y = cvt_pk_bf16(v0[2], v0[3]); w.z = cvt_pk_bf16(v1[0], v1[1]); w.w = cvt_pk_bf16(v1[2], v1[3]);
@@ -124,9 +231,10 @@
 #pragma unroll
         for (int ai = 0; ai < 2; ++ai)
 #pragma unroll
-            for (int m = 0; m < 4; ++m) { bf16_t* rowp = O + (size_t)(row0 + ai * HALF + m * 16) * ldc + col0;
-#pragma unroll
-                for (int bj = 0; bj < 2; ++bj) { f32x4 v0 = acc[ai][bj][m][0] + bv[bj][0], v1 = acc[ai][bj][m][1] + bv[bj][1];
+            for (int m = 0; m < 4; ++m) { bf16_t* rowp = O + (size_t)u.pm * o_pm + (size_t)u.pn * o_pn + (size_t)(wr * 64 + fr + ai * HALF + m * 16) * ldc + wc * 32 + 8 * fq;
+                float rsc = 1.f; if (rscale) { const f32x4 pr = *(const f32x4*)(rscale + 4 * (size_t)(row0 + ai * HALF + m * 16)); rsc = 1.0f / sqrtf(((pr[0] + pr[1]) + (pr[2] + pr[3])) * (1.f / 1024.f) + EPS); }
+#pragma unroll
+                for (int bj = 0; bj < 2; ++bj) { f32x4 v0 = acc[ai][bj][m][0] * rsc + bv[bj][0], v1 = acc[ai][bj][m][1] * rsc + bv[bj][1];
                     if (act == 1) {
 #pragma unroll
                         for (int e = 0; e < 4; ++e) { float a = fmaxf(v0[e], 0.f), b = fmaxf(v1[e], 0.f); v0[e] = a * a; v1[e] = b * b; }
@@ -141,6 +249,7 @@
     }
 };
 
+template <int MODE>
 __device__ __forceinline__ void gemm_phase(LAS unsigned char* lds, const Gemm g, const StaticOrder& S, const Epi& E) {
     const int tid = opaque_tid(), wid = __builtin_amdgcn_readfirstlane(tid >> 6), lane = tid & 63, wr = wid >> 2, wc = wid & 3, fr = lane & 15, fq = lane >> 4;
     const int K = g.K, nt = K / BK;
@@ -200,7 +309,7 @@
             PG8_WAIT_V(8); PG8_WAIT_L(0); PG8_BAR; PG8_MMA(1, 0, At, B0); PG8_MMA(1, 1, At, B1); PG8_BAR; PG8_SCHED;
         }
         if (wr == 0) PG8_BAR;
-        E(acc, cur, wr, wc, fr, fq, lds + XS_OFF);
+        E.template run<MODE>(acc, cur, wr, wc, fr, fq, lds + XS_OFF);
         if (!has_next) break;
 #pragma unroll
         for (int a = 0; a < 2; ++a)
@@ -237,11 +346,18 @@
 enum { I_X = 0, I_MEM, I_RELB, I_MIXPRE, I_MIXPOST, I_WIN, I_POOLW, I_POOLS, I_CONVW, I_CONVB, I_CLNG, I_CLNB, I_CPW, I_CKPOS, I_CKW1, I_CKW2,
        I_CVPOS, I_CVW1, I_CVW2, I_WOUT, I_XAPRE, I_XAPOST, I_MEMG, I_WQ, I_WK, I_WV, I_WO, I_MLPPRE, I_MLPPOST, I_W1, I_W2 };
 
-__device__ __forceinline__ void tr_item(const float* W, int K, int N, int Npad, bf16_t* WT, LAS float* scr, int item, int lane) {
+__device__ __forceinline__ void tr_item(const float* W, int K, int N, int Npad, bf16_t* WT, LAS float* scr, int item, int lane, const float* gk = nullptr) {
     const int nblk = Npad / 32, kb = item / nblk, nb = item % nblk, k0 = 64 * kb, n0 = 32 * nb;
-    const int nn = n0 + (lane & 31);
-#pragma unroll 8
-    for (int i = 0; i < 32; ++i) { const int kk = 2 * i + (lane >> 5); scr[kk * 33 + (lane & 31)] = (nn < N) ? W[(size_t)(k0 + kk) * N + nn] : 0.f; }
+    const int krow = lane >> 3, nq = n0 + 4 * (lane & 7);
+#pragma unroll
+    for (int hb = 0; hb < 2; ++hb) {
+        f32x4 wv4[4];
+#pragma unroll
+        for (int i = 0; i < 4; ++i) { const int kk = 8 * (4 * hb + i) + krow; wv4[i] = (nq < N) ? *(const f32x4*)(W + (size_t)(k0 + kk) * N + nq) : (f32x4){0.f, 0.f, 0.f, 0.f}; }
+#pragma unroll
+        for (int i = 0; i < 4; ++i) { const int kk = 8 * (4 * hb + i) + krow; f32x4 w = wv4[i]; if (gk) w = w * gk[k0 + kk];
+            LAS float* d = scr + kk * 33 + 4 * (lane & 7); d[0] = w.x; d[1] = w.y; d[2] = w.z; d[3] = w.w; }
+    }
     asm volatile("s_waitcnt lgkmcnt(0)" ::: "memory");
     const int c = lane & 7;
 #pragma unroll
@@ -259,6 +375,31 @@
     u32x2* o8 = (u32x2*)orow + lane;
 #pragma unroll
     for (int j = 0; j < 4; ++j) { const f32x4 gg = gr[64 * j]; u32x2 w; w.x = pk2(v[j].x * rstd * gg.x, v[j].y * rstd * gg.y); w.y = pk2(v[j].z * rstd * gg.z, v[j].w * rstd * gg.w); o8[64 * j] = w; }
+}
+
+constexpr int TR_IN = 16 * 72, TR_SQ = 16 * 32, TR_1 = 16 * 128, TR_2 = 64 * 32, TR_C1 = 32 * 8, TR_C2 = 4 * 8, TR_PW = 4 * 8;
+constexpr int TR_PER_L = TR_IN + 4 * TR_SQ + TR_1 + TR_2 + 2 * TR_C1 + 2 * TR_C2 + TR_PW;
+__device__ __forceinline__ void tr_dispatch(const Params& p, LAS float* scr, int l, int r, int lane) {
+    unsigned char* wl = p.ws + WS_W + (size_t)l * WS_WL;
+    if (r < TR_SQ) { tr_item(p.in[I_WK] + (size_t)l * DM * DM, DM, DM, DM, (bf16_t*)(wl + W_K), scr, r, lane); return; } r -= TR_SQ;
+    if (r < TR_SQ) { tr_item(p.in[I_WV] + (size_t)l * DM * DM, DM, DM, DM, (bf16_t*)(wl + W_V), scr, r, lane); return; } r -= TR_SQ;
+    if (r < TR_SQ) { tr_item(p.in[I_WO] + (size_t)l * DM * DM, DM, DM, DM, (bf16_t*)(wl + W_O), scr, r, lane); return; } r -= TR_SQ;
+    if (r < TR_IN) { tr_item(p.in[I_WIN] + (size_t)l * DM * 2072, DM, 2072, DINP, (bf16_t*)(wl + W_IN), scr, r, lane, p.in[I_MIXPRE] + l * DM); return; } r -= TR_IN;
+    if (r < TR_SQ) { tr_item(p.in[I_WOUT] + (size_t)l * DM * DM, DM, DM, DM, (bf16_t*)(wl + W_OUT), scr, r, lane); return; } r -= TR_SQ;
+    if (r < TR_1) { tr_item(p.in[I_W1] + (size_t)l * DM * FF, DM, FF, FF, (bf16_t*)(wl + W_1), scr, r, lane, p.in[I_MLPPRE] + l * DM); return; } r -= TR_1;
+    if (r < TR_2) { tr_item(p.in[I_W2] + (size_t)l * FF * DM, FF, DM, DM, (bf16_t*)(wl + W_2), scr, r, lane); return; } r -= TR_2;
+    if (r < TR_C1) { tr_item(p.in[I_CKW1] + (size_t)l * 2048 * 256, 2048, 256, 256, (bf16_t*)(wl + W_CK1), scr, r, lane); return; } r -= TR_C1;
+    if (r < TR_C1) { tr_item(p.in[I_CVW1] + (size_t)l * 2048 * 256, 2048, 256, 256, (bf16_t*)(wl + W_CV1), scr, r, lane); return; } r -= TR_C1;
+    if (r < TR_C2) { tr_item(p.in[I_CKW2] + (size_t)l * 256 * 64, 256, 64, 256, (bf16_t*)(wl + W_CK2), scr, r, lane); return; } r -= TR_C2;
+    if (r < TR_C2) { tr_item(p.in[I_CVW2] + (size_t)l * 256 * 64, 256, 64, 256, (bf16_t*)(wl + W_CV2), scr, r, lane); return; } r -= TR_C2;
+    tr_item(p.in[I_CPW] + (size_t)l * 256 * 256, 256, 256, 256, (bf16_t*)(wl + W_CPW), scr, r, lane);
+}
+__device__ __forceinline__ void deferred_transposes(const Params& p, LAS unsigned char* lds, int bx, int G) {
+    const int tid = opaque_tid(), lane = tid & 63, wave = tid >> 6;
+    if (bx < 64) return;
+    LAS float* scr = (LAS float*)(lds + wave * 16384);
+    const int gw = (bx - 64) * 8 + wave, NGW = (G - 64) * 8;
+    for (int it = gw; it < TR_PER_L - 3 * TR_SQ; it += NGW) tr_dispatch(p, scr, 1, 3 * TR_SQ + it, lane);
 }
 
 __device__ __forceinline__ void prologue_phase(const Params& p, LAS unsigned char* lds, int vcu, int G) {
@@ -266,23 +407,13 @@
     LAS float* scr = (LAS float*)(lds + wave * 16384);
     const int gw = vcu * 8 + wave, NGW = G * 8;
     unsigned char* ws = p.ws;
-    constexpr int I_IN = 16 * 72, I_SQ = 16 * 32, I_1 = 16 * 128, I_2 = 64 * 32, I_C1 = 32 * 8, I_C2 = 4 * 8, I_PW = 4 * 8;
-    constexpr int PER_L = I_IN + 5 * I_SQ + I_1 + I_2 + 2 * I_C1 + 2 * I_C2 + I_PW;
-    for (int it = gw; it < 2 * PER_L; it += NGW) {
-        const int l = it / PER_L; int r = it % PER_L; unsigned char* wl = ws + WS_W + (size_t)l * WS_WL;
-        if (r < I_IN) { tr_item(p.in[I_WIN] + (size_t)l * DM * 2072, DM, 2072, DINP, (bf16_t*)(wl + W_IN), scr, r, lane); continue; } r -= I_IN;
-        if (r < I_SQ) { tr_item(p.in[I_WOUT] + (size_t)l * DM * DM, DM, DM, DM, (bf16_t*)(wl + W_OUT), scr, r, lane); continue; } r -= I_SQ;
-        if (r < I_SQ) { tr_item(p.in[I_WQ] + (size_t)l * DM * DM, DM, DM, DM, (bf16_t*)(wl + W_Q), scr, r, lane); continue; } r -= I_SQ;
-        if (r < I_SQ) { tr_item(p.in[I_WO] + (size_t)l * DM * DM, DM, DM, DM, (bf16_t*)(wl + W_O), scr, r, lane); continue; } r -= I_SQ;
-        if (r < I_SQ) { tr_item(p.in[I_WK] + (size_t)l * DM * DM, DM, DM, DM, (bf16_t*)(wl + W_K), scr, r, lane); continue; } r -= I_SQ;
-        if (r < I_SQ) { tr_item(p.in[I_WV] + (size_t)l * DM * DM, DM, DM, DM, (bf16_t*)(wl + W_V), scr, r, lane); continue; } r -= I_SQ;
-        if (r < I_1) { tr_item(p.in[I_W1] + (size_t)l * DM * FF, DM, FF, FF, (bf16_t*)(wl + W_1), scr, r, lane); continue; } r -= I_1;
-        if (r < I_2) { tr_item(p.in[I_W2] + (size_t)l * FF * DM, FF, DM, DM, (bf16_t*)(wl + W_2), scr, r, lane); continue; } r -= I_2;
-        if (r < I_C1) { tr_item(p.in[I_CKW1] + (size_t)l * 2048 * 256, 2048, 256, 256, (bf16_t*)(wl + W_CK1), scr, r, lane); continue; } r -= I_C1;
-        if (r < I_C1) { tr_item(p.in[I_CVW1] + (size_t)l * 2048 * 256, 2048, 256, 256, (bf16_t*)(wl + W_CV1), scr, r, lane); continue; } r -= I_C1;
-        if (r < I_C2) { tr_item(p.in[I_CKW2] + (size_t)l * 256 * 64, 256, 64, 256, (bf16_t*)(wl + W_CK2), scr, r, lane); continue; } r -= I_C2;
-        if (r < I_C2) { tr_item(p.in[I_CVW2] + (size_t)l * 256 * 64, 256, 64, 256, (bf16_t*)(wl + W_CV2), scr, r, lane); continue; } r -= I_C2;
-        tr_item(p.in[I_CPW] + (size_t)l * 256 * 256, 256, 256, 256, (bf16_t*)(wl + W_CPW), scr, r, lane);
+    constexpr int N_PRO = TR_PER_L + 3 * TR_SQ;
+    for (int it = gw; it < N_PRO; it += NGW) { if (it < TR_PER_L) tr_dispatch(p, scr, 0, it, lane); else tr_dispatch(p, scr, 1, it - TR_PER_L, lane); }
+    for (int e = vcu * 512 + tid; e < 2 * DM * DM / 4; e += G * 512) {
+        const int l = e / (DM * DM / 4), r = e % (DM * DM / 4), k = r / (DM / 4);
+        const f32x4 w = ((const f32x4*)(p.in[I_WQ] + (size_t)l * DM * DM))[r]; const float gk = p.in[I_XAPRE][l * DM + k];
+        u32x2 o; o.x = pk2(w.x * gk, w.y * gk); o.y = pk2(w.z * gk, w.w * gk);
+        ((u32x2*)(ws + WS_W + (size_t)l * WS_WL + W_Q))[r] = o;
     }
     for (int e = vcu * 512 + tid; e < 2 * 65536; e += G * 512) {
         const int l = e >> 16, n = (e >> 8) & 255, k = e & 255;
@@ -308,45 +439,15 @@
     }
     for (int m = gw; m < 2 * NB * NMEM; m += NGW) { const int l = m / (NB * NMEM), r = m % (NB * NMEM);
         rms_row_to_bf16(p.in[I_MEM] + (size_t)r * DM, p.in[I_MEMG] + l * DM, (bf16_t*)(ws + WS_W + (size_t)l * WS_WL + W_MEMN) + (size_t)r * DM, lane); }
-    for (int m = gw; m < MTOK; m += NGW) rms_row_to_bf16(p.in[I_X] + (size_t)m * DM, p.in[I_MIXPRE], (bf16_t*)(ws + WS_XN) + (size_t)m * DM, lane);
-}
-
-__device__ __forceinline__ void rowwise_phase(const float* xsrc, float* xdst, const bf16_t* mix, const float* gpost, const float* gnext, bf16_t* xn, int vcu, int G) {
-    const int tid = opaque_tid(), lane = tid & 63, wave = tid >> 6;
-    const int gw = vcu * 8 + wave, NGW = G * 8;
-    f32x4 xa[4]; u32x2 ma[4];
-    if (gw < MTOK) {
-#pragma unroll
-        for (int j = 0; j < 4; ++j) { xa[j] = ((const f32x4*)(xsrc + (size_t)gw * DM))[lane + 64 * j]; ma[j] = ((const u32x2*)(mix + (size_t)gw * DM))[lane + 64 * j]; }
-    }
     for (int m = gw; m < MTOK; m += NGW) {
-        f32x4 xb[4]; u32x2 mb[4]; const int mn = m + NGW;
-        if (mn < MTOK) {
-#pragma unroll
-            for (int j = 0; j < 4; ++j) { xb[j] = ((const f32x4*)(xsrc + (size_t)mn * DM))[lane + 64 * j]; mb[j] = ((const u32x2*)(mix + (size_t)mn * DM))[lane + 64 * j]; }
-        } else {
-#pragma unroll
-            for (int j = 0; j < 4; ++j) { xb[j] = xa[j]; mb[j] = ma[j]; }
-        }
-        f32x4 y[4], x[4]; float s = 0.f;
-#pragma unroll
-        for (int j = 0; j < 4; ++j) { const u32x2 w = ma[j]; x[j] = xa[j];
-            y[j].x = __builtin_bit_cast(float, w.x << 16); y[j].y = __builtin_bit_cast(float, w.x & 0xffff0000u); y[j].z = __builtin_bit_cast(float, w.y << 16); y[j].w = __builtin_bit_cast(float, w.y & 0xffff0000u);
-            s += (y[j].x * y[j].x + y[j].y * y[j].y) + (y[j].z * y[j].z + y[j].w * y[j].w); }
-        const float rstd = 1.f / sqrtf(wave_sum(s) * (1.f / DM) + EPS);
-        float s2 = 0.f;
-#pragma unroll
-        for (int j = 0; j < 4; ++j) { const f32x4 gg = ((const f32x4*)gpost)[lane + 64 * j]; x[j] = x[j] + y[j] * rstd * gg;
-            s2 += (x[j].x * x[j].x + x[j].y * x[j].y) + (x[j].z * x[j].z + x[j].w * x[j].w);
-            ((f32x4*)(xdst + (size_t)m * DM))[lane + 64 * j] = x[j]; }
-        if (gnext) {
-            const float r2 = 1.f / sqrtf(wave_sum(s2) * (1.f / DM) + EPS);
-            u32x2* o8 = (u32x2*)(xn + (size_t)m * DM) + lane;
-#pragma unroll
-            for (int j = 0; j < 4; ++j) { const f32x4 gg = ((const f32x4*)gnext)[lane + 64 * j]; u32x2 w; w.x = pk2(x[j].x * r2 * gg.x, x[j].y * r2 * gg.y); w.y = pk2(x[j].z * r2 * gg.z, x[j].w * r2 * gg.w); o8[64 * j] = w; }
-        }
-#pragma unroll
-        for (int j = 0; j < 4; ++j) { xa[j] = xb[j]; ma[j] = mb[j]; }
+        const f32x4* xr = (const f32x4*)(p.in[I_X] + (size_t)m * DM) + lane; f32x4 v[4]; float sq = 0.f;
+#pragma unroll
+        for (int j = 0; j < 4; ++j) { v[j] = xr[64 * j]; sq += (v[j].x * v[j].x + v[j].y * v[j].y) + (v[j].z * v[j].z + v[j].w * v[j].w); }
+        sq = wave_sum(sq);
+        u32x2* o8 = (u32x2*)((bf16_t*)(ws + WS_XRES) + (size_t)m * DM) + lane;
+#pragma unroll
+        for (int j = 0; j < 4; ++j) { u32x2 w; w.x = pk2(v[j].x, v[j].y); w.y = pk2(v[j].z, v[j].w); o8[64 * j] = w; }
+        if (lane == 0) ((f32x4*)(ws + WS_XB2))[m] = (f32x4){sq, 0.f, 0.f, 0.f};
     }
 }
 
@@ -366,38 +467,58 @@
 #pragma unroll
                 for (int e = 0; e < 4; ++e) { const unsigned aw = a[e], gw_ = gt[e];
                     const float a0 = __builtin_bit_cast(float, aw << 16), a1 = __builtin_bit_cast(float, aw & 0xffff0000u), g0 = __builtin_bit_cast(float, gw_ << 16), g1 = __builtin_bit_cast(float, gw_ & 0xffff0000u);
-                    o[e] = pk2(a0 / (1.f + __expf(-g0)), a1 / (1.f + __expf(-g1))); } }
+                    o[e] = pk2(a0 * __builtin_amdgcn_rcpf(1.f + __expf(-g0)), a1 * __builtin_amdgcn_rcpf(1.f + __expf(-g1))); } }
             *(LAS u32x4*)(hT + jr * 256 + ch) = o; }
-        { const int c = tid & 255, half = tid >> 8; const int w = 2 << (c >> 6);
-          const bf16_t* up = PROJ + (size_t)b * SEQ * DINP + c;
-          float sum = 0.f; const int ts = t0 + half * 32;
-          for (int d = 1; d < w; ++d) { const int t = ts - d; if (t >= 0) sum += bf2f(up[(size_t)t * DINP]); }
-          for (int i = 0; i < 32; ++i) { const int t = ts + i; const float ut = bf2f(up[(size_t)t * DINP]); sum += ut;
-              const int cnt = (t + 1 < w) ? (t + 1) : w; const float d = sum / (float)cnt - ut;
-              ACT[((size_t)b * SEQ + t) * 512 + c] = (bf16_t)f2bf(d);
-              const int tb = t - w + 1; if (tb >= 0) sum -= bf2f(up[(size_t)tb * DINP]); } }
+        { LAS bf16_t* pT = (LAS bf16_t*)cv;
+          for (int it = tid; it < 79 * 32; it += 512) { const int jr = it >> 5, ch = (it & 31) * 8; const int t = t0 - 15 + jr;
+              u32x4 o = (u32x4){0u, 0u, 0u, 0u};
+              if (t >= 0) o = *(const u32x4*)(PROJ + ((size_t)b * SEQ + t) * DINP + ch);
+              *(LAS u32x4*)(pT + jr * 256 + ch) = o; } }
         for (int it = tid; it < 64 * 32; it += 512) { const int i = it >> 5, cc = it & 31; const int which = cc >> 4, g = (cc >> 3) & 1, d8 = (cc & 7) * 8;
             const u32x4 v = *(const u32x4*)(PROJ + (R0 + i) * DINP + 1280 + cc * 8);
             bf16_t* dst = (which ? VCR : KCR) + (((size_t)(b * 2 + g) * SEQ + t0 + i) * 64 + d8); *(u32x4*)dst = v; }
         __syncthreads();
+        { const int c = tid & 255, half = tid >> 8; const int w = 2 << (c >> 6);
+          LAS const bf16_t* pT = (LAS const bf16_t*)cv + c;
+          float sum = 0.f; const int i0 = half * 32;
+          for (int d = 1; d < w; ++d) sum += bf2f(pT[(15 + i0 - d) * 256]);
+          for (int i = i0; i < i0 + 32; ++i) { const int t = t0 + i; const float ut = bf2f(pT[(15 + i) * 256]); sum += ut;
+              const int cnt = (t + 1 < w) ? (t + 1) : w; const float d = sum / (float)cnt - ut;
+              ACT[(R0 + i) * 512 + c] = (bf16_t)f2bf(d);
+              sum -= bf2f(pT[(15 + i - w + 1) * 256]); } }
+        __syncthreads();
         { const int c = tid & 255, half = tid >> 8; float wv[31];
 #pragma unroll
           for (int k = 0; k < 31; ++k) wv[k] = cw[k * 256 + c];
           const float bias = cb[c];
-          for (int i = half * 32; i < half * 32 + 32; ++i) { float a = bias;
-#pragma unroll
-              for (int k = 0; k < 31; ++k) a += wv[k] * bf2f(hT[(i + k) * 256 + c]);
-              cv[i * 256 + c] = a; } }
+#pragma unroll 1
+          for (int pass = 0; pass < 2; ++pass) { const int i0 = half * 32 + pass * 16; float a[16];
+#pragma unroll
+              for (int i = 0; i < 16; ++i) a[i] = bias;
+#pragma unroll
+              for (int j = 0; j < 46; ++j) { const float hv = bf2f(hT[(i0 + j) * 256 + c]);
+#pragma unroll
+                  for (int i = 0; i < 16; ++i) if (j - i >= 0 && j - i <= 30) a[i] += wv[j - i] * hv; }
+#pragma unroll
+              for (int i = 0; i < 16; ++i) cv[(i0 + i) * 256 + c] = a[i]; } }
         __syncthreads();
-        for (int i = wave * 8; i < wave * 8 + 8; ++i) { const f32x4 x = *(LAS f32x4*)(cv + i * 256 + lane * 4);
-            const float mu = wave_sum((x.x + x.y) + (x.z + x.w)) * (1.f / 256.f);
-            const f32x4 dd = x - mu; const float var = wave_sum((dd.x * dd.x + dd.y * dd.y) + (dd.z * dd.z + dd.w * dd.w)) * (1.f / 256.f);
-            const float rs = 1.f / sqrtf(var + EPS); const f32x4 gg = *(const f32x4*)(lg + lane * 4), bb = *(const f32x4*)(lb + lane * 4);
-            f32x4 y = dd * rs * gg + bb;
-#pragma unroll
-            for (int e = 0; e < 4; ++e) y[e] = y[e] / (1.f + __expf(-y[e]));
-            u32x2 w; w.x = pk2(y.x, y.y); w.y = pk2(y.z, y.w);
-            *(u32x2*)(ACT + (R0 + i) * 512 + 256 + lane * 4) = w; }
+        for (int ib = wave * 8; ib < wave * 8 + 8; ib += 4) { f32x4 x[4]; float s1[4], s2[4];
+#pragma unroll
+            for (int q = 0; q < 4; ++q) { x[q] = *(LAS f32x4*)(cv + (ib + q) * 256 + lane * 4); s1[q] = (x[q].x + x[q].y) + (x[q].z + x[q].w); }
+#pragma unroll
+            for (int q = 0; q < 4; ++q) s1[q] = wave_sum(s1[q]);
+#pragma unroll
+            for (int q = 0; q < 4; ++q) { x[q] = x[q] - s1[q] * (1.f / 256.f); s2[q] = (x[q].x * x[q].x + x[q].y * x[q].y) + (x[q].z * x[q].z + x[q].w * x[q].w); }
+#pragma unroll
+            for (int q = 0; q < 4; ++q) s2[q] = wave_sum(s2[q]);
+            const f32x4 gg = *(const f32x4*)(lg + lane * 4), bb = *(const f32x4*)(lb + lane * 4);
+#pragma unroll
+            for (int q = 0; q < 4; ++q) { const float rs = 1.f / sqrtf(s2[q] * (1.f / 256.f) + EPS);
+                f32x4 y = x[q] * rs * gg + bb;
+#pragma unroll
+                for (int e = 0; e < 4; ++e) y[e] = y[e] * __builtin_amdgcn_rcpf(1.f + __expf(-y[e]));
+                u32x2 w; w.x = pk2(y.x, y.y); w.y = pk2(y.z, y.w);
+                *(u32x2*)(ACT + (R0 + ib + q) * 512 + 256 + lane * 4) = w; } }
         __syncthreads();
     }
 }
@@ -436,11 +557,20 @@
       for (int d0 = 0; d0 < 4; ++d0) { const bf16x8 b0 = *(LAS const bf16x8*)(kb + d0 * 2048), b1 = *(LAS const bf16x8*)(kb + d0 * 2048 + 512);
           p0 = __builtin_amdgcn_mfma_f32_32x32x16_bf16(b0, qr[d0], p0, 0, 0, 0); p1 = __builtin_amdgcn_mfma_f32_32x32x16_bf16(b1, qr[d0], p1, 0, 0, 0); } }
     if (general) {
-#pragma unroll
-        for (int r = 0; r < 16; ++r) { const int kv = crow(r, hi); const int d0 = Dbase - KS * kv, d1 = d0 - KS * 32;
-            bool v0 = d0 >= 0 && rowvalid, v1 = d1 >= 0 && rowvalid; if (BR == 3) { v0 = v0 && d0 < 512; v1 = v1 && d1 < 512; }
-            const int i0 = d0 < 0 ? 0 : (d0 > 128 ? 128 : d0), i1 = d1 < 0 ? 0 : (d1 > 128 ? 128 : d1);
-            p0[r] = v0 ? p0[r] + lutr[i0] : NEGV; p1[r] = v1 ? p1[r] + lutr[i1] : NEGV; }
+        asm volatile("" : "+v"(Dbase));
+#pragma unroll
+        for (int r4 = 0; r4 < 16; r4 += 4) {
+            float b0[4], b1[4];
+#pragma unroll
+            for (int e = 0; e < 4; ++e) { const int kv = crow(r4 + e, hi); const int d0 = Dbase - KS * kv, d1 = d0 - KS * 32;
+                const int i0 = d0 < 0 ? 0 : (d0 > 128 ? 128 : d0), i1 = d1 < 0 ? 0 : (d1 > 128 ? 128 : d1);
+                b0[e] = lutr[i0]; b1[e] = lutr[i1]; }
+            asm volatile("" : "+v"(b0[0]), "+v"(b0[1]), "+v"(b0[2]), "+v"(b0[3]), "+v"(b1[0]), "+v"(b1[1]), "+v"(b1[2]), "+v"(b1[3]));
+#pragma unroll
+            for (int e = 0; e < 4; ++e) { const int r = r4 + e; const int kv = crow(r, hi); const int d0 = Dbase - KS * kv, d1 = d0 - KS * 32;
+                bool v0 = d0 >= 0 && rowvalid, v1 = d1 >= 0 && rowvalid; if (BR == 3) { v0 = v0 && d0 < 512; v1 = v1 && d1 < 512; }
+                p0[r] = v0 ? p0[r] + b0[e] : NEGV; p1[r] = v1 ? p1[r] + b1[e] : NEGV; }
+        }
     } else {
 #pragma unroll
         for (int r = 0; r < 16; ++r) { p0[r] = rowvalid ? p0[r] + farb : NEGV; p1[r] = rowvalid ? p1[r] + farb : NEGV; }
@@ -451,14 +581,14 @@
         LAS float* IMP = (LAS float*)(lds + IMP_OFF) + tok * IMP_PITCH;
         float px[4], py[4];
 #pragma unroll
-        for (int k = 0; k < 4; ++k) { px[k] = __shfl_xor(p0[4 * k + 3], 32); py[k] = __shfl_xor(p1[4 * k + 3], 32); }
+        for (int k = 0; k < 4; ++k) { px[k] = xch32(p0[4 * k + 3], hi); py[k] = xch32(p1[4 * k + 3], hi); }
 #pragma unroll
         for (int k = 0; k < 4; ++k) {
             const float pv0 = hi ? px[k] : (k == 0 ? carry : px[k > 0 ? k - 1 : 0]);
             const float pv1 = hi ? py[k] : (k == 0 ? px[3] : py[k > 0 ? k - 1 : 0]);
             float g0 = (p0[4 * k] + p0[4 * k + 1]) + (p0[4 * k + 2] + p0[4 * k + 3]) + pv0;
             float g1 = (p1[4 * k] + p1[4 * k + 1]) + (p1[4 * k + 2] + p1[4 * k + 3]) + pv1;
-            g0 += __shfl_xor(g0, 1); g0 += __shfl_xor(g0, 2); g1 += __shfl_xor(g1, 1); g1 += __shfl_xor(g1, 2);
+            g0 += shx<1>(g0); g0 += shx<2>(g0); g1 += shx<1>(g1); g1 += shx<2>(g1);
             if ((r32 & 3) == 0) { const int mi = mbase + 2 * k + hi; IMP[mi] = g0; IMP[mi + 8] = g1; }
         }
         carry = py[3];
@@ -466,7 +596,7 @@
         float mx = NEGV;
 #pragma unroll
         for (int r = 0; r < 16; ++r) mx = fmaxf(mx, fmaxf(p0[r], p1[r]));
-        mx = fmaxf(mx, __shfl_xor(mx, 32));
+        mx = max32(mx);
         const float mn = fmaxf(m, mx); const float alpha = ex2(m - mn); m = mn;
         float sm = 0.f;
 #pragma unroll
@@ -573,12 +703,20 @@
         const bool gen = k <= 2 || (BR == 3 && k >= 8);
         if (gen) {
             bool rv = true; if (BR == 2) rv = (selw[tile >> 5] >> (tile & 31)) & 1u;
-            const int Dbase = 64 * k + tok;
-#pragma unroll
-            for (int r = 0; r < 16; ++r) { const int kv = crow(r, hi); const int d0 = Dbase - kv, d1 = d0 - 32;
-                bool v0 = d0 >= 0 && rv, v1 = d1 >= 0 && rv; if (BR == 3) { v0 = v0 && d0 < 512; v1 = v1 && d1 < 512; }
-                const int i0 = d0 < 0 ? 0 : (d0 > 128 ? 128 : d0), i1 = d1 < 0 ? 0 : (d1 > 128 ? 128 : d1);
-                sc0[r] = v0 ? sc0[r] + lutr[i0] : NEGV; sc1[r] = v1 ? sc1[r] + lutr[i1] : NEGV; }
+            int Dbase = 64 * k + tok; asm volatile("" : "+v"(Dbase));
+#pragma unroll
+            for (int r4 = 0; r4 < 16; r4 += 4) {
+                float b0[4], b1[4];
+#pragma unroll
+                for (int e = 0; e < 4; ++e) { const int kv = crow(r4 + e, hi); const int d0 = Dbase - kv, d1 = d0 - 32;
+                    const int i0 = d0 < 0 ? 0 : (d0 > 128 ? 128 : d0), i1 = d1 < 0 ? 0 : (d1 > 128 ? 128 : d1);
+                    b0[e] = lutr[i0]; b1[e] = lutr[i1]; }
+                asm volatile("" : "+v"(b0[0]), "+v"(b0[1]), "+v"(b0[2]), "+v"(b0[3]), "+v"(b1[0]), "+v"(b1[1]), "+v"(b1[2]), "+v"(b1[3]));
+#pragma unroll
+                for (int e = 0; e < 4; ++e) { const int r = r4 + e; const int kv = crow(r, hi); const int d0 = Dbase - kv, d1 = d0 - 32;
+                    bool v0 = d0 >= 0 && rv, v1 = d1 >= 0 && rv; if (BR == 3) { v0 = v0 && d0 < 512; v1 = v1 && d1 < 512; }
+                    sc0[r] = v0 ? sc0[r] + b0[e] : NEGV; sc1[r] = v1 ? sc1[r] + b1[e] : NEGV; }
+            }
         }
         LAS const char* vp = (LAS const char*)(lds + VB0 + slot_c * 8192 + ((lane >> 4) & 1) * 32 + (lane & 3) * 8 + (4 * hi + ((lane & 15) >> 2)) * 64);
         s16x4 va[4], vb[4];
@@ -589,7 +727,7 @@
 #pragma unroll
           for (int r = 4; r < 16; r += 4) { rm = fmaxf(fmaxf(rm, sc0[r]), sc0[r + 1]); rb = fmaxf(fmaxf(rb, sc0[r + 2]), sc0[r + 3]); rm = fmaxf(fmaxf(rm, sc1[r]), sc1[r + 1]); rb = fmaxf(fmaxf(rb, sc1[r + 2]), sc1[r + 3]); }
           rm = fmaxf(rm, rb); }
-        rm = fmaxf(rm, __shfl_xor(rm, 32));
+        rm = max32(rm);
         const bool need = (k == 0) || rm > 8.f;
         if (__any(need)) {
             const float dl = need ? rm : 0.f;
@@ -600,7 +738,7 @@
 #pragma unroll
                 for (int r = 0; r < 16; ++r) { sn0[r] -= dl; sn1[r] -= dl; }
             }
-            const float alpha = ex2(-dl); l *= alpha;
+            const float alpha = (k == 0) ? 1.f : ex2(-dl); l *= alpha;
             if (hi == 0) wsf[r32] = alpha;
             asm volatile("s_waitcnt lgkmcnt(0)" ::: "memory");
 #pragma unroll
@@ -698,28 +836,25 @@
     bf16_t* CAT = (bf16_t*)(p.ws + WS_CAT);
     const int t0 = qt * 64; const size_t R0 = (size_t)b * SEQ;
     const int q = wid * 32 + r32, tok = q >> 2, head = q & 3;
-    { LAS float* lut = (LAS float*)(lds + LUT_OFF);
-      for (int e = tid; e < 4 * 129; e += 512) { const int r = e / 129, d = e % 129; const int bk = d >= 128 ? 31 : rel_bucket_dev(d);
-          lut[r * LUT_PITCH + d] = p.in[I_RELB][bk * 8 + g * 4 + r] * LOG2E; }
-      if (tid < 256) ((LAS unsigned*)(lds + SEL_OFF))[tid] = 0u; }
+    if (tid < 256) ((LAS unsigned*)(lds + SEL_OFF))[tid] = 0u;
     const bf16_t* qrow = PROJ + (R0 + t0 + tok) * DINP;
     bf16x8 qr[4];
 #pragma unroll
     for (int d0 = 0; d0 < 4; ++d0) qr[d0] = *(const bf16x8*)(qrow + 768 + (g * 4 + head) * 64 + d0 * 16 + hi * 8);
-    float gate[3];
-#pragma unroll
-    for (int br = 0; br < 3; ++br) gate[br] = 1.f / (1.f + __expf(-bf2f(qrow[2048 + (g * 4 + head) * 3 + br])));
+    LAS float* gslot = (LAS float*)(lds + 153600) + (wid * 64 + lane) * 3;
+#pragma unroll
+    for (int br = 0; br < 3; ++br) gslot[br] = __builtin_amdgcn_rcpf(1.f + __expf(-bf2f(qrow[2048 + (g * 4 + head) * 3 + br])));
     __syncthreads();
     f32x16 o[2];
     const int nct = (4 * qt + 3 + 63) / 64;
     float mc = NEGV, lc = 0.f;
     o[0] = f32x16{}; o[1] = f32x16{};
     run_branch<0>(lds, KC, VC, 256, 0, 1, nct, qr, o, mc, lc, 0.f, t0, qt, tok, head, lane, wid);
-    lc += __shfl_xor(lc, 32);
+    lc = sum32(lc);
     const float linvc = (mc > -1e29f && lc > 0.f) ? 1.f / lc : 0.f;
     { float md = 0.f, ld = 0.f; float mcc = mc;
       run_branch<1>(lds, KC, VC, 256, 0, 1, nct, qr, o, mcc, ld, linvc, t0, qt, tok, head, lane, wid); (void)md; }
-    accum_branch(lds, o, gate[0], true, lane, wid);
+    accum_branch(lds, o, ((LAS float*)(lds + 153600))[(wid * 64 + lane) * 3 + 0], true, lane, wid);
     __syncthreads();
     { LAS float* G = (LAS float*)(lds + IMP_OFF); LAS unsigned* selw = (LAS unsigned*)(lds + SEL_OFF);
       const int i = tid >> 3, sub = tid & 7; const int cur = qt;
@@ -728,31 +863,53 @@
           for (int mm = 0; mm < 16; ++mm) { const int j = sub + 8 * mm; if (j <= cur) { float sc;
               if (j == 0 || j == cur || j == cur - 1) G[i * IMP_PITCH + j] = 1e30f; } }
           __syncthreads();
-          for (int mm = 0; mm < 16; ++mm) { const int j = sub + 8 * mm; if (j <= cur) { const float sj = G[i * IMP_PITCH + j]; int cnt = 0;
-              for (int jj = 0; jj <= cur; ++jj) { const float s2 = G[i * IMP_PITCH + jj]; cnt += (s2 > sj || (s2 == sj && jj < j)) ? 1 : 0; }
-              if (cnt < 16) atomicOr((unsigned*)&selw[i * 4 + (j >> 5)], 1u << (j & 31)); } }
+          unsigned long long kj[16];
+#pragma unroll
+          for (int mm = 0; mm < 16; ++mm) { const int j = sub + 8 * mm;
+              kj[mm] = (j <= cur) ? (((unsigned long long)__float_as_uint(G[i * IMP_PITCH + j]) << 7) | (unsigned)(127 - j)) : 0ull; }
+          unsigned long long T = 0ull;
+          for (int bit = 38; bit >= 0; --bit) { const unsigned long long trial = T | (1ull << bit); int cnt = 0;
+#pragma unroll
+              for (int mm = 0; mm < 16; ++mm) cnt += (kj[mm] >= trial) ? 1 : 0;
+              cnt += shxi<1>(cnt); cnt += shxi<2>(cnt); cnt += shxi<4>(cnt);
+              if (cnt >= 16) T = trial; }
+#pragma unroll
+          for (int mm = 0; mm < 16; ++mm) { const int j = sub + 8 * mm; if (j <= cur && kj[mm] >= T) atomicOr((unsigned*)&selw[i * 4 + (j >> 5)], 1u << (j & 31)); }
       } }
     __syncthreads();
     { float ms = NEGV, ls = 0.f; o[0] = f32x16{}; o[1] = f32x16{};
       run_pipe<2>(lds, PROJ + R0 * DINP + 1536 + g * 64, PROJ + R0 * DINP + 1664 + g * 64, qt + 1, qr, o, ls, qt, tok, head, lane, wid); (void)ms;
-      ls += __shfl_xor(ls, 32);
-      accum_branch(lds, o, gate[1] / ls, false, lane, wid); }
+      ls = sum32(ls);
+      accum_branch(lds, o, ((LAS float*)(lds + 153600))[(wid * 64 + lane) * 3 + 1] / ls, false, lane, wid); }
     { float mw = NEGV, lw = 0.f; o[0] = f32x16{}; o[1] = f32x16{};
       const int nw = qt + 1 < 9 ? qt + 1 : 9;
       run_pipe<3>(lds, PROJ + R0 * DINP + 1792 + g * 64, PROJ + R0 * DINP + 1920 + g * 64, nw, qr, o, lw, qt, tok, head, lane, wid); (void)mw;
-      lw += __shfl_xor(lw, 32);
-      accum_branch(lds, o, gate[2] / lw, false, lane, wid); }
-    { LAS const float* st = (LAS const float*)(lds + OST_OFF) + wid * 2048 + lane;
-#pragma unroll
-    for (int r = 0; r < 16; ++r) { const int qq = wid * 32 + crow(r, hi); const int tk = qq >> 2, hd = qq & 3;
-        bf16_t* dst = CAT + (R0 + t0 + tk) * DM + 512 + (g * 4 + hd) * 64 + r32;
-        dst[0] = (bf16_t)f2bf(st[(r * 2) * 64]); dst[32] = (bf16_t)f2bf(st[(r * 2 + 1) * 64]); } }
+      lw = sum32(lw);
+      accum_branch(lds, o, ((LAS float*)(lds + 153600))[(wid * 64 + lane) * 3 + 2] / lw, false, lane, wid); }
+    { int l2 = lane; asm volatile("" : "+v"(l2));
+      const int r32s = l2 & 31, his = l2 >> 5;
+      LAS const float* st = (LAS const float*)(lds + OST_OFF) + wid * 2048 + l2;
+      LAS bf16_t* T = (LAS bf16_t*)(lds + KB0 + wid * 4096);
+#pragma unroll
+      for (int r = 0; r < 16; ++r) { const int row = crow(r, his);
+          T[row * 64 + r32s] = (bf16_t)f2bf(st[(r * 2) * 64]); T[row * 64 + 32 + r32s] = (bf16_t)f2bf(st[(r * 2 + 1) * 64]); }
+      asm volatile("s_waitcnt lgkmcnt(0)" ::: "memory");
+#pragma unroll
+      for (int i = 0; i < 4; ++i) { const int row = i * 8 + (l2 >> 3), ch = l2 & 7; const u32x4 v = *(LAS const u32x4*)(T + row * 64 + ch * 8);
+          const int qq = wid * 32 + row; const int tk = qq >> 2, hd = qq & 3;
+          *(u32x4*)(CAT + (R0 + t0 + tk) * DM + 512 + (g * 4 + hd) * 64 + ch * 8) = v; }
+      asm volatile("s_waitcnt lgkmcnt(0)" ::: "memory"); }
     __syncthreads();
 }
 
 __device__ __forceinline__ void nsa_phase(const Params& p, int l, LAS unsigned char* lds, int vcu, int G) {
     for (int v = vcu; v < 256; v += G) {
         const int bg = v >> 4, s = v & 15;
+        { const int tid = opaque_tid(); const int g = bg & 1; LAS float* lut = (LAS float*)(lds + LUT_OFF);
+          __syncthreads();
+          for (int e = tid; e < 4 * 129; e += 512) { const int r = e / 129, d = e % 129; const int bk = d >= 128 ? 31 : rel_bucket_dev(d);
+              lut[r * LUT_PITCH + d] = p.in[I_RELB][bk * 8 + g * 4 + r] * LOG2E; }
+          __syncthreads(); }
         for (int i = 0; i < 8; ++i) { const int qt = (i >> 1) * 32 + ((i & 1) ? 31 - s : s); nsa_unit(p, l, lds, bg >> 1, bg & 1, qt); }
     }
 }
@@ -775,7 +932,7 @@
 struct XcdBarrier { unsigned* bar; unsigned x; volatile LAS unsigned* st; };
 __device__ __forceinline__ XcdBarrier xcd_barrier_post(unsigned* bar, volatile LAS unsigned* st) {
     XcdBarrier b; b.bar = bar; b.x = xb_xcc_id(); b.st = st;
-    if (threadIdx.x == 0) (void)xb_add(&bar[XB_XCNT(b.x)], 1u);
+    if (opaque_tid() == 0) (void)xb_add(&bar[XB_XCNT(b.x)], 1u);
     return b;
 }
 __device__ __forceinline__ void xcd_barrier_complete(unsigned* bar, unsigned x, unsigned& nloc, unsigned& nx) {
@@ -794,7 +951,7 @@
 __device__ __forceinline__ void xcd_barrier(const XcdBarrier& b) {
     asm volatile("s_waitcnt vmcnt(0)" ::: "memory");
     __syncthreads();
-    if (threadIdx.x == 0) {
+    if (opaque_tid() == 0) {
         unsigned* bar = b.bar;
         __builtin_amdgcn_s_waitcnt(0);
         unsigned nloc = b.st[0], nx = b.st[1];
@@ -828,7 +985,12 @@
     const int vcu = (G % 8 == 0) ? (bx % 8) * (G / 8) + bx / 8 : bx;
     unsigned char* ws = p.ws;
     volatile LAS unsigned* misc = (volatile LAS unsigned*)(lds + MISC_OFF);
-    if (threadIdx.x < 2) misc[threadIdx.x] = 0u;
+    if (threadIdx.x < 3) misc[threadIdx.x] = 0u;
+    __syncthreads();
+    if ((threadIdx.x & 63) == 0) {
+        const unsigned hw = (unsigned)__builtin_amdgcn_s_getreg((5 << 11) | 4) & 63u;
+        misc[4 + hw] = threadIdx.x >> 6;
+    }
     __syncthreads();
     const XcdBarrier xbar = xcd_barrier_post((unsigned*)ws, misc);
     for (int ph = p.ph_lo; ph < p.ph_hi; ++ph) {
@@ -837,8 +999,8 @@
             const int l = (ph - 1) / 15, k = (ph - 1) % 15 + 1;
             unsigned char* wl = ws + WS_W + (size_t)l * WS_WL;
             int njobs = 0;
-            if (k == 1) njobs = (l == 0) ? 5 : 1; else if (k == 3) njobs = 4; else if (k == 4) njobs = 2;
-            else if (k == 6 || k == 8 || k == 9 || k == 10 || k == 11 || k == 13 || k == 14) njobs = 1;
+            if (k == 1) njobs = (l == 0) ? 5 : 1; else if (k == 3) njobs = (l == 0) ? 20 : 4; else if (k == 4) njobs = 2;
+            else if (k == 6 || k == 9 || k == 11 || k == 13 || k == 14) njobs = 1;
 #ifndef PROBE_MASK
 #define PROBE_MASK 0
 #endif
@@ -847,40 +1009,45 @@
             for (int job = 0; job < njobs; ++job) {
                 pg8::Gemm g; pg8::Epi E; int M = MTOK, N = DM, c0 = 0;
                 g.a_pn = 0; g.b_batch = 0; g.mtpb = 1 << 30; g.lda = DM; g.ldb = DM; g.K = DM;
-                E.bias = nullptr; E.act = 0; E.sc_lo = 0; E.sc_hi = 0; E.sc = 1.f; E.ldc = DM;
-                if (k == 1 && job == 0) { g.A = (const bf16_t*)(ws + WS_XN); g.Bt = (const bf16_t*)(wl + W_IN); N = DINP; E.O = (bf16_t*)(ws + WS_PROJ); E.ldc = DINP; E.sc_lo = 3; E.sc_hi = 5; E.sc = 0.125f * LOG2E; }
+                E.bias = nullptr; E.act = 0; E.sc_lo = 0; E.sc_hi = 0; E.sc = 1.f; E.ldc = DM; E.o_pn = 256; bool o_pm_set = false;
+                E.xres = (const bf16_t*)(ws + WS_XRES); E.xres_out = (bf16_t*)(ws + WS_XRES); E.xout_f32 = nullptr; E.gpost = nullptr; E.rstd_out = (float*)(ws + WS_RSTD); E.rscale = nullptr; E.xb1 = (float*)(ws + WS_XB1); E.xb2 = (float*)(ws + WS_XB2); E.cnt1 = (unsigned*)(ws + CTL_CNT1); E.cnt2 = (unsigned*)(ws + CTL_CNT2); E.want = 0u;
+                if (k == 1 && job == 0) { E.rscale = (const float*)(ws + WS_XB2); g.A = (const bf16_t*)(ws + WS_XRES); g.Bt = (const bf16_t*)(wl + W_IN); N = DINP; E.O = (bf16_t*)(ws + WS_PROJ); E.ldc = DINP; E.sc_lo = 3; E.sc_hi = 5; E.sc = 0.125f * LOG2E; }
                 else if (k == 1) { const int ll = (job - 1) >> 1; unsigned char* w2 = ws + WS_W + (size_t)ll * WS_WL;
-                    if ((job - 1) & 1) { g.A = (const bf16_t*)(w2 + W_V); g.Bt = (const bf16_t*)(w2 + W_MEMN); M = DM; N = NB * NMEM; E.O = (bf16_t*)(ws + WS_VMT + (size_t)ll * 4 * MiB); E.ldc = NB * NMEM; }
+                    if ((job - 1) & 1) { g.A = (const bf16_t*)(w2 + W_MEMN); g.Bt = (const bf16_t*)(w2 + W_V); M = NB * NMEM; N = DM; E.O = (bf16_t*)(ws + WS_VMT + (size_t)ll * 4 * MiB); }
                     else { g.A = (const bf16_t*)(w2 + W_MEMN); g.Bt = (const bf16_t*)(w2 + W_K); M = NB * NMEM; N = DM; E.O = (bf16_t*)(ws + WS_KM + (size_t)ll * 4 * MiB); }
                     c0 = 32 * (job - 1); }
                 else if (k == 3 && job < 2) { g.A = (const bf16_t*)(ws + (job ? WS_VCRAW : WS_KCRAW)); g.lda = 1024; g.K = 2048; g.Bt = (const bf16_t*)(wl + (job ? W_CV1 : W_CK1)); g.ldb = 2048;
                     M = 8192; N = 256; E.O = (bf16_t*)(ws + (job ? WS_HIDV : WS_HIDK)); E.ldc = 256; E.act = 2; E.bias = (const float*)(wl + (job ? W_CB1V : W_CB1K)); c0 = job * 32; }
+                else if (k == 3 && job >= 4) { const int q = job - 4, ll = q >> 3, h = q & 3, kind = (q >> 2) & 1; unsigned char* w2 = ws + WS_W + (size_t)ll * WS_WL;
+                    g.K = 256; c0 = 32 * (q & 7);
+                    if (kind == 0) { g.A = (const bf16_t*)(ws + WS_KM + (size_t)ll * 4 * MiB) + h * 256; g.Bt = (const bf16_t*)(w2 + W_Q) + h * 256; M = NB * NMEM; N = DM;
+                        E.O = (bf16_t*)(ws + WS_WQK + (size_t)ll * 16 * MiB) + (size_t)h * 256 * DM; E.o_pm = (unsigned)(DM * DM); o_pm_set = true; }
+                    else { g.A = (const bf16_t*)(w2 + W_O) + h * 256; g.Bt = (const bf16_t*)(ws + WS_VMT + (size_t)ll * 4 * MiB) + h * 256; M = DM; N = NB * NMEM;
+                        E.O = (bf16_t*)(ws + WS_VWO + (size_t)ll * 16 * MiB) + h * 256; E.o_pn = (unsigned)(DM * DM); } }
                 else if (k == 3) { g.A = (const bf16_t*)(ws + WS_ACT) + (job == 3 ? 256 : 0); g.lda = 512; g.K = 256; g.Bt = (const bf16_t*)(wl + (job == 3 ? W_CPW : W_POOL)); g.ldb = 256;
                     N = 256; E.O = (bf16_t*)(ws + WS_CAT) + (job == 3 ? 256 : 0); c0 = 64; }
                 else if (k == 4) { g.A = (const bf16_t*)(ws + (job ? WS_HIDV : WS_HIDK)); g.lda = 256; g.K = 256; g.Bt = (const bf16_t*)(wl + (job ? W_CV2 : W_CK2)); g.ldb = 256;
                     M = 8192; N = 256; E.O = (bf16_t*)(ws + (job ? WS_VC : WS_KC)); E.ldc = 256; c0 = job * 32; }
-                else if (k == 6) { g.A = (const bf16_t*)(ws + WS_CAT); g.Bt = (const bf16_t*)(wl + W_OUT); E.O = (bf16_t*)(ws + WS_MIX); }
-                else if (k == 8) { g.A = (const bf16_t*)(ws + WS_XN); g.Bt = (const bf16_t*)(wl + W_Q); E.O = (bf16_t*)(ws + WS_CAT); E.sc_lo = 0; E.sc_hi = 4; E.sc = 0.0625f * LOG2E; }
-                else if (k == 9) { g.A = (const bf16_t*)(ws + WS_CAT); g.a_pn = 256; g.K = 256; g.Bt = (const bf16_t*)(ws + WS_KM + (size_t)l * 4 * MiB); g.b_pn = 256; g.b_batch = (size_t)NMEM * DM; g.mtpb = 32;
-                    E.O = (bf16_t*)(ws + WS_PROJ); E.act = 3; }
-                else if (k == 10) { g.A = (const bf16_t*)(ws + WS_PROJ); g.a_pn = 256; g.K = 256; g.Bt = (const bf16_t*)(ws + WS_VMT + (size_t)l * 4 * MiB); g.ldb = NB * NMEM; g.b_pn = (size_t)256 * NB * NMEM; g.b_batch = 256; g.mtpb = 32;
-                    E.O = (bf16_t*)(ws + WS_CAT); }
-                else if (k == 11) { g.A = (const bf16_t*)(ws + WS_CAT); g.Bt = (const bf16_t*)(wl + W_O); E.O = (bf16_t*)(ws + WS_MIX); }
-                else if (k == 13) { g.A = (const bf16_t*)(ws + WS_XN); g.Bt = (const bf16_t*)(wl + W_1); N = FF; E.O = (bf16_t*)(ws + WS_HID); E.ldc = FF; E.act = 1; }
-                else { g.A = (const bf16_t*)(ws + WS_HID); g.lda = FF; g.K = FF; g.Bt = (const bf16_t*)(wl + W_2); g.ldb = FF; E.O = (bf16_t*)(ws + WS_MIX); }
-                if (!(k == 9 || k == 10)) g.b_pn = (size_t)256 * g.ldb;
+                else if (k == 6) { g.A = (const bf16_t*)(ws + WS_CAT); g.Bt = (const bf16_t*)(wl + W_OUT); E.act = 4;
+                    E.gpost = p.in[I_MIXPOST] + l * DM; E.want = 32u * (unsigned)(3 * l + 1); }
+                else if (k == 9) { g.A = (const bf16_t*)(ws + WS_XRES); g.Bt = (const bf16_t*)(ws + WS_WQK + (size_t)l * 16 * MiB); g.b_batch = (size_t)DM * DM; g.mtpb = 32;
+                    E.rscale = (const float*)(ws + WS_XB2); E.sc_lo = 0; E.sc_hi = 4; E.sc = 0.0625f * LOG2E; E.O = (bf16_t*)(ws + WS_PROJ); E.act = 3; }
+                else if (k == 11) { g.A = (const bf16_t*)(ws + WS_PROJ); g.Bt = (const bf16_t*)(ws + WS_VWO + (size_t)l * 16 * MiB); g.b_batch = (size_t)DM * DM; g.mtpb = 32; E.act = 4;
+                    E.gpost = p.in[I_XAPOST] + l * DM; E.want = 32u * (unsigned)(3 * l + 2); }
+                else if (k == 13) { E.rscale = (const float*)(ws + WS_XB2); g.A = (const bf16_t*)(ws + WS_XRES); g.Bt = (const bf16_t*)(wl + W_1); N = FF; E.O = (bf16_t*)(ws + WS_HID); E.ldc = FF; E.act = 1; }
+                else { g.A = (const bf16_t*)(ws + WS_HID); g.lda = FF; g.K = FF; g.Bt = (const bf16_t*)(wl + W_2); g.ldb = FF; E.act = 4;
+                    E.gpost = p.in[I_MLPPOST] + l * DM; if (l == 1) { E.xout_f32 = p.out; E.rstd_out = nullptr; } E.want = 32u * (unsigned)(3 * l + 3); }
+                g.b_pn = (size_t)256 * g.ldb;
+                if (!o_pm_set) E.o_pm = 256u * (unsigned)E.ldc;
                 pg8::StaticOrder S; S.init(M, N, G, (bx - c0 + 4 * G) % G);
-                pg8::gemm_phase(lds, g, S, E);
+                if (E.act == 4) pg8::gemm_phase<1>(lds, g, S, E); else if (E.act == 3) pg8::gemm_phase<2>(lds, g, S, E); else pg8::gemm_phase<0>(lds, g, S, E);
             }
             if (k == 2) prep_phase(p, l, lds, vcu, G);
+            else if (k == 3 && l == 0 && rep == 0) deferred_transposes(p, lds, bx, G);
             else if (k == 5) nsa::nsa_phase(p, l, lds, vcu, G);
             }
-            if (0) {}
-            else if (k == 7) rowwise_phase(l == 0 ? p.in[I_X] : p.out, p.out, (const bf16_t*)(ws + WS_MIX), p.in[I_MIXPOST] + l * DM, p.in[I_XAPRE] + l * DM, (bf16_t*)(ws + WS_XN), vcu, G);
-            else if (k == 12) rowwise_phase(p.out, p.out, (const bf16_t*)(ws + WS_MIX), p.in[I_XAPOST] + l * DM, p.in[I_MLPPRE] + l * DM, (bf16_t*)(ws + WS_XN), vcu, G);
-            else if (k == 15) rowwise_phase(p.out, p.out, (const bf16_t*)(ws + WS_MIX), p.in[I_MLPPOST] + l * DM, l == 0 ? p.in[I_MIXPRE] + DM : nullptr, (bf16_t*)(ws + WS_XN), vcu, G);
-        }
-        if (ph + 1 < p.ph_hi) { if (ph == 0) grid.sync(); else xcd_barrier(xbar); }
+        }
+        if (ph + 1 < p.ph_hi) { const int kk = ph == 0 ? 0 : (ph - 1) % 15 + 1; if (p.ph_hi > 64) grid.sync(); else if (!(kk == 7 || kk == 8 || kk == 10 || kk == 12 || kk == 15)) xcd_barrier(xbar); }
     }
 }
 
@@ -901,7 +1068,7 @@
     for (int i = 0; i < 31; ++i) p.in[i] = (const float*)d_in[i];
     p.out = (float*)d_out; p.ws = (unsigned char*)d_ws; p.ph_lo = 0; p.ph_hi = 31;
     void* args[] = {&p};
-    (void)hipMemsetAsync(d_ws, 0, 16384, stream);
+    (void)hipMemsetAsync(d_ws, 0, CTL_ZERO, stream);
     hipError_t e = hipLaunchCooperativeKernel((const void*)hybrid_fwd, dim3(grid), dim3(512), args, LDS_BYTES, stream);
     if (e != hipSuccess) fprintf(stderr, "cooperative launch failed: %s (grid %d)\n", hipGetErrorString(e), grid);
 }
```
